# Kernel optimization log

Hardware: AMD Instinct MI355X
Metric: run time of the kernel (lower is better)

The kernel has to match this reference:

```python
"""One inference step (prompt group + sample group) of a 2-layer hybrid causal decoder trunk.

Each layer is post-norm with DeepNorm residual scaling:
  x1 = LayerNorm(ALPHA * x  + Mixer(x))
  x2 = LayerNorm(ALPHA * x1 + ConvFFN(x1))
Mixer: ONE combined input projection of x whose columns are partitioned into
  [z (D_INNER) | xBC (D_INNER + 2*N_GROUPS*D_STATE) | dt (N_HEADS) | pool input (D_POOL) | gate logits (2*D_MODEL)].
  Branch A: Mamba-2 SSD (grouped B/C, depthwise causal conv width 4 on x/B/C, chunked
            state-space-duality scan, D skip, SiLU(z)-gated grouped RMSNorm), projected D_INNER -> D_MODEL.
  Branch B: multi-scale causal pooling (4 channel groups, trailing means over 2/4/8/16 positions
            via cumulative sums, minus the token), per-group linear map, per-channel scale (D_MODEL wide).
  Merge: sigmoid(gate_A) * A + sigmoid(gate_B) * B, then ONE output projection.
ConvFFN: up-projection to [gate|value], depthwise causal conv width 3, silu(gate)*value, down-projection.

Inputs:
  x_prompt        (BATCH, SEQ, D_MODEL)           positions 0..SEQ-1, no prior state
  x_sample        (DEC_BATCH, DEC_SEQ, D_MODEL)   positions PAST_LEN..PAST_LEN+DEC_SEQ-1
  state_ssm       (DEPTH, DEC_BATCH, N_HEADS, HEAD_DIM, D_STATE)   SSD recurrent state
  state_ssd_conv  (DEPTH, DEC_BATCH, CONV_K-1, CONV_DIM)           last pre-conv x/B/C rows
  state_pool      (DEPTH, DEC_BATCH, POOL_BUF, D_POOL)             last 15 pooling-input rows
  state_ffn_conv  (DEPTH, DEC_BATCH, FFN_K-1, 2*D_FF)              last 2 up-projected FFN rows
  followed by the layer weights (leading DEPTH axis).
Outputs (tuple):
  y_prompt (BATCH, SEQ, D_MODEL), y_sample (DEC_BATCH, DEC_SEQ, D_MODEL),
  new_ssm_prompt (DEPTH, BATCH, N_HEADS, HEAD_DIM, D_STATE), new_ssd_conv_prompt (DEPTH, BATCH, CONV_K-1, CONV_DIM),
  new_pool_prompt (DEPTH, BATCH, POOL_BUF, D_POOL), new_ffn_conv_prompt (DEPTH, BATCH, FFN_K-1, 2*D_FF),
  new_ssm_sample (DEPTH, DEC_BATCH, N_HEADS, HEAD_DIM, D_STATE), new_ssd_conv_sample (DEPTH, DEC_BATCH, CONV_K-1, CONV_DIM),
  new_pool_sample (DEPTH, DEC_BATCH, POOL_BUF, D_POOL), new_ffn_conv_sample (DEPTH, DEC_BATCH, FFN_K-1, 2*D_FF)
"""
import math
import jax, jax.numpy as jnp
from jax import lax

D_MODEL = 2048
BATCH = 4
SEQ = 2048
DEPTH = 2
DEC_BATCH = 128
DEC_SEQ = 1
PAST_LEN = 16384

HEAD_DIM = 64
D_INNER = 2 * D_MODEL
N_HEADS = D_INNER // HEAD_DIM
N_GROUPS = 8
D_STATE = 128
CONV_K = 4
CONV_DIM = D_INNER + 2 * N_GROUPS * D_STATE
CHUNK = 128
D_POOL = D_MODEL
POOL_WINDOWS = (2, 4, 8, 16)
POOL_GROUPS = len(POOL_WINDOWS)
POOL_GC = D_POOL // POOL_GROUPS
POOL_BUF = max(POOL_WINDOWS) - 1
D_FF = 5504
FFN_K = 3
D_IN_TOTAL = D_INNER + CONV_DIM + N_HEADS + D_POOL + 2 * D_MODEL
IN_SPLITS = (D_INNER, D_INNER + CONV_DIM, D_INNER + CONV_DIM + N_HEADS,
             D_INNER + CONV_DIM + N_HEADS + D_POOL)
ALPHA = (2 * DEPTH) ** 0.25
BETA = (8 * DEPTH) ** -0.25
LN_EPS = 1e-5
RMS_EPS = 1e-5


def layer_norm(x, g, b):
    xf = x.astype(jnp.float32)
    mu = jnp.mean(xf, axis=-1, keepdims=True)
    var = jnp.mean(jnp.square(xf - mu), axis=-1, keepdims=True)
    y = (xf - mu) * lax.rsqrt(var + LN_EPS) * g.astype(jnp.float32) + b.astype(jnp.float32)
    return y.astype(x.dtype)


def gated_rmsnorm(y, z, w):
    v = y.astype(jnp.float32) * jax.nn.silu(z.astype(jnp.float32))
    shp = v.shape
    v = v.reshape(shp[:-1] + (N_GROUPS, shp[-1] // N_GROUPS))
    v = v * lax.rsqrt(jnp.mean(jnp.square(v), axis=-1, keepdims=True) + RMS_EPS)
    return v.reshape(shp) * w.astype(jnp.float32)


def causal_dwconv(u, buf, w, b):
    """Depthwise causal conv. u (b,l,c), buf (b,K-1,c) previous rows, w (K,c), b (c)."""
    k = w.shape[0]
    l = u.shape[1]
    ext = jnp.concatenate([buf.astype(u.dtype), u], axis=1)
    y = b
    for j in range(k):
        y = y + ext[:, j:j + l] * w[j]
    return y, ext[:, -(k - 1):]


def ssd_scan(xs, dt, a, bm, cm, s0):
    """Chunked SSD scan (exact per-token causal).
    xs (b,l,h,p), dt (b,l,h) f32, a (h) negative, bm/cm (b,l,g,n), s0 (b,h,p,n)."""
    bsz, l, h, p = xs.shape
    g, n = bm.shape[2], bm.shape[3]
    r = h // g
    q = min(CHUNK, l)
    nc = -(-l // q)
    pad = nc * q - l
    if pad:
        pw4 = ((0, 0), (0, pad), (0, 0), (0, 0))
        xs = jnp.pad(xs, pw4)
        bm = jnp.pad(bm, pw4)
        cm = jnp.pad(cm, pw4)
        dt = jnp.pad(dt, ((0, 0), (0, pad), (0, 0)))
    xs = xs.astype(jnp.float32).reshape(bsz, nc, q, g, r, p)
    dt = dt.reshape(bsz, nc, q, g, r)
    bm = bm.astype(jnp.float32).reshape(bsz, nc, q, g, n)
    cm = cm.astype(jnp.float32).reshape(bsz, nc, q, g, n)
    a_cum = jnp.cumsum(dt * a.reshape(g, r), axis=2)
    xdt = xs * dt[..., None]
    causal = jnp.tril(jnp.ones((q, q), dtype=bool))[:, :, None, None]
    seg = a_cum[:, :, :, None] - a_cum[:, :, None]
    decay = jnp.where(causal, jnp.exp(jnp.where(causal, seg, 0.0)), 0.0)
    cb = jnp.einsum('bcign,bcjgn->bcijg', cm, bm)
    y_diag = jnp.einsum('bcijgr,bcjgrp->bcigrp', cb[..., None] * decay, xdt)
    end_decay = jnp.exp(a_cum[:, :, -1:] - a_cum)
    chunk_states = jnp.einsum('bcjgn,bcjgrp->bcgrpn', bm, xdt * end_decay[..., None])
    chunk_decay = jnp.exp(a_cum[:, :, -1])

    def step(s, inp):
        st, dc = inp
        return s * dc[..., None, None] + st, s

    s_init = s0.astype(jnp.float32).reshape(bsz, g, r, p, n)
    s_final, s_prev = lax.scan(step, s_init,
                               (jnp.moveaxis(chunk_states, 1, 0), jnp.moveaxis(chunk_decay, 1, 0)))
    s_prev = jnp.moveaxis(s_prev, 0, 1)
    y_off = jnp.einsum('bcign,bcgrpn->bcigrp', cm, s_prev) * jnp.exp(a_cum)[..., None]
    y = (y_diag + y_off).reshape(bsz, nc * q, h, p)[:, :l]
    return y, s_final.reshape(bsz, h, p, n)


def pool_mix(u, buf, start_pos, w_pool, scale):
    """Multi-scale trailing mean pooling minus identity. u (b,l,D_POOL), buf (b,POOL_BUF,D_POOL)."""
    bsz, l, c = u.shape
    pb = buf.shape[1]
    ext = jnp.concatenate([buf.astype(u.dtype), u], axis=1)
    cs = jnp.concatenate([jnp.zeros((bsz, 1, c), jnp.float32),
                          jnp.cumsum(ext.astype(jnp.float32), axis=1)], axis=1)
    end = cs[:, pb + 1:]
    pos = start_pos + jnp.arange(l)
    means = []
    for gi, win in enumerate(POOL_WINDOWS):
        sl = slice(gi * POOL_GC, (gi + 1) * POOL_GC)
        win_sum = end[..., sl] - cs[:, pb + 1 - win: pb + 1 - win + l, sl]
        cnt = jnp.minimum(win, pos + 1).astype(jnp.float32)
        means.append(win_sum / cnt[None, :, None])
    pooled = jnp.concatenate(means, axis=-1) - u.astype(jnp.float32)
    pooled = pooled.reshape(bsz, l, POOL_GROUPS, POOL_GC)
    out = jnp.einsum('blgc,gcd->blgd', pooled, w_pool.astype(jnp.float32)).reshape(bsz, l, c)
    out = out * scale.astype(jnp.float32)
    return out.astype(u.dtype), ext[:, -pb:]


def layer(x, s_ssm, s_conv, s_pool, s_ffn, start_pos, lw):
    (w_in, b_gate, conv_w, conv_b, dt_bias, a_log, d_skip, norm_w, w_br, w_pool, pool_scale,
     w_out, ln1_g, ln1_b, w_up, fconv_w, fconv_b, w_down, ln2_g, ln2_b) = lw
    bsz, l, _ = x.shape
    proj = x @ w_in
    z, xbc, dt_raw, pool_in, gate_raw = jnp.split(proj, IN_SPLITS, axis=-1)
    xbc, new_conv = causal_dwconv(xbc, s_conv, conv_w, conv_b)
    xbc = jax.nn.silu(xbc)
    xs, bm, cm = jnp.split(xbc, (D_INNER, D_INNER + N_GROUPS * D_STATE), axis=-1)
    xs = xs.reshape(bsz, l, N_HEADS, HEAD_DIM)
    bm = bm.reshape(bsz, l, N_GROUPS, D_STATE)
    cm = cm.reshape(bsz, l, N_GROUPS, D_STATE)
    dt = jax.nn.softplus(dt_raw.astype(jnp.float32) + dt_bias.astype(jnp.float32))
    a = -jnp.exp(a_log.astype(jnp.float32))
    y, new_ssm = ssd_scan(xs, dt, a, bm, cm, s_ssm)
    y = y + d_skip.astype(jnp.float32)[:, None] * xs.astype(jnp.float32)
    y = gated_rmsnorm(y.reshape(bsz, l, D_INNER), z, norm_w).astype(x.dtype)
    y_a = y @ w_br
    y_b, new_pool = pool_mix(pool_in, s_pool, start_pos, w_pool, pool_scale)
    g_a, g_b = jnp.split(jax.nn.sigmoid(gate_raw + b_gate), 2, axis=-1)
    mix = (g_a * y_a + g_b * y_b) @ w_out
    x1 = layer_norm(ALPHA * x + mix, ln1_g, ln1_b)
    h, new_ffn = causal_dwconv(x1 @ w_up, s_ffn, fconv_w, fconv_b)
    hg, hv = jnp.split(h, 2, axis=-1)
    x2 = layer_norm(ALPHA * x1 + (jax.nn.silu(hg) * hv) @ w_down, ln2_g, ln2_b)
    return x2, new_ssm.astype(x.dtype), new_conv, new_pool, new_ffn


def setup_inputs(seed: int = 0) -> dict:
    key = jax.random.key(seed)
    ks = jax.random.split(key, 32)
    f32 = jnp.float32
    nrm = lambda k, shp, s: jax.random.normal(k, shp, f32) * s
    dt0 = jnp.exp(jax.random.uniform(ks[10], (DEPTH, N_HEADS), f32)
                  * (math.log(0.1) - math.log(0.001)) + math.log(0.001))
    return {
        "x_prompt": nrm(ks[0], (BATCH, SEQ, D_MODEL), 1.0),
        "x_sample": nrm(ks[1], (DEC_BATCH, DEC_SEQ, D_MODEL), 1.0),
        "state_ssm": nrm(ks[2], (DEPTH, DEC_BATCH, N_HEADS, HEAD_DIM, D_STATE), 0.1),
        "state_ssd_conv": nrm(ks[3], (DEPTH, DEC_BATCH, CONV_K - 1, CONV_DIM), 1.0),
        "state_pool": nrm(ks[4], (DEPTH, DEC_BATCH, POOL_BUF, D_POOL), 1.0),
        "state_ffn_conv": nrm(ks[5], (DEPTH, DEC_BATCH, FFN_K - 1, 2 * D_FF), 1.0),
        "w_in": nrm(ks[6], (DEPTH, D_MODEL, D_IN_TOTAL), D_MODEL ** -0.5),
        "b_gate": nrm(ks[7], (DEPTH, 2 * D_MODEL), 0.02),
        "conv_w": nrm(ks[8], (DEPTH, CONV_K, CONV_DIM), CONV_K ** -0.5),
        "conv_b": nrm(ks[9], (DEPTH, CONV_DIM), 0.02),
        "dt_bias": jnp.log(jnp.expm1(dt0)),
        "a_log": jnp.log(jax.random.uniform(ks[11], (DEPTH, N_HEADS), f32, 1.0, 16.0)),
        "d_skip": 1.0 + nrm(ks[12], (DEPTH, N_HEADS), 0.02),
        "ssd_norm_w": 1.0 + nrm(ks[13], (DEPTH, D_INNER), 0.02),
        "w_ssd_branch": nrm(ks[14], (DEPTH, D_INNER, D_MODEL), D_INNER ** -0.5),
        "w_pool": nrm(ks[15], (DEPTH, POOL_GROUPS, POOL_GC, POOL_GC), POOL_GC ** -0.5),
        "pool_scale": 1.0 + nrm(ks[16], (DEPTH, D_POOL), 0.1),
        "w_out": nrm(ks[17], (DEPTH, D_MODEL, D_MODEL), BETA * D_MODEL ** -0.5),
        "ln1_g": 1.0 + nrm(ks[18], (DEPTH, D_MODEL), 0.02),
        "ln1_b": nrm(ks[19], (DEPTH, D_MODEL), 0.02),
        "w_up": nrm(ks[20], (DEPTH, D_MODEL, 2 * D_FF), D_MODEL ** -0.5),
        "ffn_conv_w": nrm(ks[21], (DEPTH, FFN_K, 2 * D_FF), FFN_K ** -0.5),
        "ffn_conv_b": nrm(ks[22], (DEPTH, 2 * D_FF), 0.02),
        "w_down": nrm(ks[23], (DEPTH, D_FF, D_MODEL), BETA * D_FF ** -0.5),
        "ln2_g": 1.0 + nrm(ks[24], (DEPTH, D_MODEL), 0.02),
        "ln2_b": nrm(ks[25], (DEPTH, D_MODEL), 0.02),
    }


def reference(x_prompt, x_sample, state_ssm, state_ssd_conv, state_pool, state_ffn_conv,
              w_in, b_gate, conv_w, conv_b, dt_bias, a_log, d_skip, ssd_norm_w, w_ssd_branch,
              w_pool, pool_scale, w_out, ln1_g, ln1_b, w_up, ffn_conv_w, ffn_conv_b, w_down,
              ln2_g, ln2_b):
    yp, ys = x_prompt, x_sample
    bp = x_prompt.shape[0]
    dtp = x_prompt.dtype
    p_ssm, p_conv, p_pool, p_ffn = [], [], [], []
    s_ssm, s_conv, s_pool, s_ffn = [], [], [], []
    for i in range(DEPTH):
        lw = (w_in[i], b_gate[i], conv_w[i], conv_b[i], dt_bias[i], a_log[i], d_skip[i],
              ssd_norm_w[i], w_ssd_branch[i], w_pool[i], pool_scale[i], w_out[i],
              ln1_g[i], ln1_b[i], w_up[i], ffn_conv_w[i], ffn_conv_b[i], w_down[i],
              ln2_g[i], ln2_b[i])
        yp, a1, a2, a3, a4 = layer(
            yp,
            jnp.zeros((bp, N_HEADS, HEAD_DIM, D_STATE), dtp),
            jnp.zeros((bp, CONV_K - 1, CONV_DIM), dtp),
            jnp.zeros((bp, POOL_BUF, D_POOL), dtp),
            jnp.zeros((bp, FFN_K - 1, 2 * D_FF), dtp),
            0, lw)
        ys, b1, b2, b3, b4 = layer(ys, state_ssm[i], state_ssd_conv[i], state_pool[i],
                                   state_ffn_conv[i], PAST_LEN, lw)
        p_ssm.append(a1); p_conv.append(a2); p_pool.append(a3); p_ffn.append(a4)
        s_ssm.append(b1); s_conv.append(b2); s_pool.append(b3); s_ffn.append(b4)
    return (yp, ys,
            jnp.stack(p_ssm), jnp.stack(p_conv), jnp.stack(p_pool), jnp.stack(p_ffn),
            jnp.stack(s_ssm), jnp.stack(s_conv), jnp.stack(s_pool), jnp.stack(s_ffn))
```

## Files before the change

kernel.hip:

```cpp
#include <hip/hip_runtime.h>
#include <cstdio>
#include <cstdint>
namespace pg8 {
#define PG8_LAS __attribute__((address_space(3)))
typedef unsigned short bf16_t;
typedef short bf16x8 __attribute__((ext_vector_type(8)));
typedef float f32x4 __attribute__((ext_vector_type(4)));
typedef unsigned u32x4 __attribute__((ext_vector_type(4)));
constexpr int BM = 256, BK = 64, HALF = 128, HTB = HALF * BK * 2  , STAGE_BYTES = 8 * HTB, NXCD = 8, WGM = 8;

__host__ __device__ __forceinline__ int lds_byte(int r, int c) { const int st = (r >> 4) * 2 + (c >> 5), rr = r & 15, cc = c & 31, ob = rr * 64 + cc * 2; return st * 1024 + (ob ^ (((ob >> 9) & 1) << 5)); }
__host__ __device__ __forceinline__ void stage_rc(int b, int& R, int& C) { const int st = b / 1024, sb = b % 1024, swz = sb ^ (((sb >> 9) & 1) << 5); R = (st >> 1) * 16 + swz / 64; C = (st & 1) * 32 + (swz % 64) / 2; }
__host__ __device__ __forceinline__ int perm32(int rho) { const int n = rho >> 4, i = rho & 15; return 8 * (i >> 2) + 4 * n + (i & 3); }

struct Unit { int pm, pn; };
struct Gemm { const bf16_t* A; const bf16_t* Bt; int M, N, K, lda, ldb, agdiv, agstride; };

struct StaticOrder {
    int nM, nN, nwg, G, c;
    __host__ __device__ void init(int M, int N, int G_, int c_) { nM = M / BM; nN = N / BM; nwg = nM * nN; G = G_; c = c_; }
    __host__ __device__ bool next(int i, Unit& u) const {
        const long L = (long)i * G + c; if (L >= nwg) return false;
        int wgid = (int)L; { const int q = nwg / NXCD, r = nwg % NXCD, xcd = wgid % NXCD, off = wgid / NXCD; wgid = (xcd < r ? xcd * (q + 1) : r * (q + 1) + (xcd - r) * q) + off; }
        const int nig = WGM * nN, gid = wgid / nig, fm = gid * WGM, gsz = (nM - fm) < WGM ? (nM - fm) : WGM;
        u.pm = fm + ((wgid % nig) % gsz); u.pn = (wgid % nig) / gsz; return true;
    }
    __device__ __forceinline__ void a_ready(const Unit&) const {}
    __device__ __forceinline__ void done(const Unit&) const {}
};

__device__ __forceinline__ unsigned cvt_pk_bf16(float lo, float hi) { unsigned r; asm volatile("v_cvt_pk_bf16_f32 %0, %1, %2" : "=v"(r) : "v"(lo), "v"(hi)); return r; }
typedef float f32x2 __attribute__((ext_vector_type(2)));
__device__ __forceinline__ f32x2 gelu_pk(f32x2 v) {
    const f32x2 av = __builtin_elementwise_abs(v), d = av * 0.2316418882f + 1.0f;
    f32x2 t; t.x = __builtin_amdgcn_rcpf(d.x); t.y = __builtin_amdgcn_rcpf(d.y);
    f32x2 q = t * 0.5307027145f + (-0.7265760135f); q = q * t + 0.7107068705f; q = q * t + (-0.142248368f); q = q * t + 0.127414796f; q = q * t;
    const f32x2 s = (v * v) * (-0.72134752044f);
    f32x2 e; e.x = __builtin_amdgcn_exp2f(s.x); e.y = __builtin_amdgcn_exp2f(s.y);
    const f32x2 m = v * (q * e), r = v - m;
    f32x2 o; o.x = v.x < 0.f ? m.x : r.x; o.y = v.y < 0.f ? m.y : r.y; return o;
}

template <int ACT  > struct EpiBf16 {
    static constexpr bool PERM = true, AFTER_DRAIN = false; static_assert(ACT == 0 || ACT == 1, "EpiBf16: ACT is 0 (none) or 1 (gelu_pk)");
    bf16_t* O; int ldc; const float* bias; int split_cols; size_t split_stride; float scale0;
    __device__ __forceinline__ void operator()(const f32x4 (&acc)[2][2][4][2], const Unit& u, int wr, int wc, int fr, int fq) const {
        const int row0 = u.pm * BM + wr * 64 + fr; int colt = u.pn * BM; bf16_t* base = O;
        float sc = 1.f; if (split_cols) { const int t = colt / split_cols; base += (size_t)t * split_stride; colt -= t * split_cols; if (t == 0) sc = scale0; }
        const int col0 = colt + wc * 32 + 8 * fq, bcol0 = u.pn * BM + wc * 32 + 8 * fq;
        f32x4 bv[2][2];
#pragma unroll
        for (int bj = 0; bj < 2; ++bj)
#pragma unroll
            for (int n = 0; n < 2; ++n) bv[bj][n] = bias ? *(const f32x4*)(bias + bcol0 + bj * HALF + 4 * n) : (f32x4){0.f, 0.f, 0.f, 0.f};
#pragma unroll
        for (int ai = 0; ai < 2; ++ai)
#pragma unroll
            for (int m = 0; m < 4; ++m) { bf16_t* rowp = base + (size_t)(row0 + ai * HALF + m * 16) * ldc + col0;
#pragma unroll
                for (int bj = 0; bj < 2; ++bj) { f32x4 v0 = acc[ai][bj][m][0] + bv[bj][0], v1 = acc[ai][bj][m][1] + bv[bj][1];
                    if (ACT == 1) { f32x2 a = gelu_pk((f32x2){v0[0], v0[1]}), b = gelu_pk((f32x2){v0[2], v0[3]}), c = gelu_pk((f32x2){v1[0], v1[1]}), d = gelu_pk((f32x2){v1[2], v1[3]});
                        v0 = (f32x4){a.x, a.y, b.x, b.y}; v1 = (f32x4){c.x, c.y, d.x, d.y}; }
                    v0 = v0 * sc; v1 = v1 * sc; u32x4 w; w.x = cvt_pk_bf16(v0[0], v0[1]); w.y = cvt_pk_bf16(v0[2], v0[3]); w.z = cvt_pk_bf16(v1[0], v1[1]); w.w = cvt_pk_bf16(v1[2], v1[3]);
                    *(u32x4*)(rowp + bj * HALF) = w; } }
    }
};

template <class Epi, class Sched, bool ALIGN_EPI = false, bool SP2 = false>
__device__ __forceinline__ void gemm_phase(PG8_LAS unsigned char* lds, const Gemm g, const Sched& S, const Epi& E, const int tid) {
    const int wid = __builtin_amdgcn_readfirstlane(tid >> 6), lane = tid & 63, wr = wid >> 2, wc = wid & 3, fr = lane & 15, fq = lane >> 4;
    const int K = g.K, nt = K / BK;
    unsigned voffA[2], voffB[2];
#pragma unroll
    for (int i = 0; i < 2; ++i) { int R, C; stage_rc(tid * 16 + i * 8192, R, C); const int Rb = Epi::PERM ? ((R & ~31) + perm32(R & 31)) : R;
        voffA[i] = (unsigned)(R * g.lda + C) * 2u; voffB[i] = (unsigned)(Rb * g.ldb + C) * 2u; }
    const size_t kstep = (size_t)(BK * 2);
    const size_t hstepA = (size_t)HALF * g.lda * 2, hstepB = (size_t)HALF * g.ldb * 2;
    const size_t tstepA = 2 * hstepA, tstepB = 2 * hstepB;
    const unsigned ldsw = (unsigned)wid * 1024u;
    const int aoff = lds_byte(wr * 64 + fr, fq * 8), boff = lds_byte(wc * 32 + fr, fq * 8);
#define PG8_SA(b, h) (((b) * 2 + (h)) * HTB)
#define PG8_SB(b, h) ((4 + (b) * 2 + (h)) * HTB)
#define PG8_STAGE(bufoff, gbase, voff) do { _Pragma("unroll") for (int _i = 0; _i < 2; ++_i) \
        __builtin_amdgcn_global_load_lds((const unsigned*)((const char*)(gbase) + (voff)[_i]), (PG8_LAS unsigned*)(lds + (bufoff) + ldsw + _i * 8192), 16, 0, 0); } while (0)
#define PG8_LDA(dst, b, h) do { _Pragma("unroll") for (int m = 0; m < 4; ++m) _Pragma("unroll") for (int k = 0; k < 2; ++k) dst[m][k] = *(const PG8_LAS bf16x8*)(lds + PG8_SA(b, h) + aoff + m * 2048 + k * 1024); } while (0)
#define PG8_LDB(dst, b, h) do { _Pragma("unroll") for (int n = 0; n < 2; ++n) _Pragma("unroll") for (int k = 0; k < 2; ++k) dst[n][k] = *(const PG8_LAS bf16x8*)(lds + PG8_SB(b, h) + boff + n * 2048 + k * 1024); } while (0)
#define PG8_MMA(ai, bj, At, Bt) do { __builtin_amdgcn_s_setprio(1); _Pragma("unroll") for (int m = 0; m < 4; ++m) _Pragma("unroll") for (int n = 0; n < 2; ++n) _Pragma("unroll") for (int k = 0; k < 2; ++k) \
        acc[ai][bj][m][n] = __builtin_amdgcn_mfma_f32_16x16x32_bf16(Bt[n][k], At[m][k], acc[ai][bj][m][n], 0, 0, 0); __builtin_amdgcn_s_setprio(0); } while (0)
#define PG8_WAIT_V(n) asm volatile("s_waitcnt vmcnt(" #n ")" ::: "memory")
#define PG8_WAIT_L(n) asm volatile("s_waitcnt lgkmcnt(" #n ")" ::: "memory")
#define PG8_BAR __builtin_amdgcn_s_barrier()
#define PG8_SCHED __builtin_amdgcn_sched_barrier(0)
    Unit cur, nxt; int ui = 0;
    if (!S.next(0, cur)) return;
    f32x4 acc[2][2][4][2];
#pragma unroll
    for (int a = 0; a < 2; ++a)
#pragma unroll
        for (int b = 0; b < 2; ++b)
#pragma unroll
            for (int m = 0; m < 4; ++m)
#pragma unroll
                for (int n = 0; n < 2; ++n) acc[a][b][m][n] = (f32x4){0.f, 0.f, 0.f, 0.f};
    bf16x8 At[4][2], B0[2][2], B1[2][2];
    const char* cA = (const char*)g.A + (size_t)cur.pm * tstepA + (size_t)((cur.pn / g.agdiv) * g.agstride) * 2; const char* cB = (const char*)g.Bt + (size_t)cur.pn * tstepB;
    S.a_ready(cur);
    if constexpr (SP2) {
        PG8_STAGE(PG8_SB(0, 0), cB, voffB); PG8_STAGE(PG8_SB(0, 1), cB + hstepB, voffB); PG8_STAGE(PG8_SA(0, 0), cA, voffA); PG8_STAGE(PG8_SA(0, 1), cA + hstepA, voffA);
        if (wr == 1) PG8_BAR;
        PG8_WAIT_V(2); PG8_BAR;
        PG8_STAGE(PG8_SB(1, 0), cB + kstep, voffB); PG8_STAGE(PG8_SA(1, 0), cA + kstep, voffA); PG8_STAGE(PG8_SB(1, 1), cB + hstepB + kstep, voffB);
        PG8_WAIT_V(6); PG8_BAR;
    } else {
        PG8_STAGE(PG8_SB(0, 0), cB, voffB); PG8_STAGE(PG8_SA(0, 0), cA, voffA); PG8_STAGE(PG8_SB(0, 1), cB + hstepB, voffB); PG8_STAGE(PG8_SA(0, 1), cA + hstepA, voffA);
        if (wr == 1) PG8_BAR;
        PG8_WAIT_V(4); PG8_BAR;
        PG8_STAGE(PG8_SB(1, 0), cB + kstep, voffB); PG8_STAGE(PG8_SA(1, 0), cA + kstep, voffA); PG8_STAGE(PG8_SB(1, 1), cB + hstepB + kstep, voffB);
        PG8_WAIT_V(6); PG8_BAR;
    }
    for (;;) {
        const bool has_next = S.next(ui + 1, nxt);
        const char* nA = has_next ? (const char*)g.A + (size_t)nxt.pm * tstepA + (size_t)((nxt.pn / g.agdiv) * g.agstride) * 2 : cA; const char* nB = has_next ? (const char*)g.Bt + (size_t)nxt.pn * tstepB : cB;
        for (int t = 0; t < nt; t += 2) {
            const bool last = (t == nt - 2);
            const char* a1 = cA + (size_t)(t + 1) * kstep;
            const char* a2 = last ? nA : cA + (size_t)(t + 2) * kstep; const char* b2 = last ? nB : cB + (size_t)(t + 2) * kstep;
            const char* a3 = a2 + kstep; const char* b3 = b2 + kstep;
            if (last && has_next) S.a_ready(nxt);
            if constexpr (SP2) {
            PG8_LDB(B0, 0, 0); PG8_LDB(B1, 0, 1); PG8_SCHED; PG8_LDA(At, 0, 0); PG8_STAGE(PG8_SA(1, 1), a1 + hstepA, voffA);
            PG8_WAIT_V(8); PG8_WAIT_L(0); PG8_BAR; PG8_MMA(0, 0, At, B0); PG8_MMA(0, 1, At, B1); PG8_BAR; PG8_SCHED;
            PG8_LDA(At, 0, 1); PG8_STAGE(PG8_SB(0, 0), b2, voffB); PG8_STAGE(PG8_SB(0, 1), b2 + hstepB, voffB); PG8_STAGE(PG8_SA(0, 0), a2, voffA);
            PG8_WAIT_V(8); PG8_WAIT_L(0); PG8_BAR; PG8_MMA(1, 0, At, B0); PG8_MMA(1, 1, At, B1); PG8_BAR; PG8_SCHED;
            PG8_LDB(B0, 1, 0); PG8_LDB(B1, 1, 1); PG8_SCHED; PG8_LDA(At, 1, 0); PG8_STAGE(PG8_SA(0, 1), a2 + hstepA, voffA);
            PG8_WAIT_V(8); PG8_WAIT_L(0); PG8_BAR; PG8_MMA(0, 0, At, B0); PG8_MMA(0, 1, At, B1); PG8_BAR; PG8_SCHED;
            PG8_LDA(At, 1, 1); PG8_STAGE(PG8_SB(1, 0), b3, voffB); PG8_STAGE(PG8_SB(1, 1), b3 + hstepB, voffB); PG8_STAGE(PG8_SA(1, 0), a3, voffA);
            PG8_WAIT_V(8); PG8_WAIT_L(0); PG8_BAR; PG8_MMA(1, 0, At, B0); PG8_MMA(1, 1, At, B1); PG8_BAR; PG8_SCHED;
            } else {
            PG8_LDB(B0, 0, 0); PG8_SCHED; PG8_LDA(At, 0, 0); PG8_STAGE(PG8_SA(1, 1), a1 + hstepA, voffA);
            PG8_WAIT_L(8); PG8_BAR; PG8_WAIT_L(0); PG8_MMA(0, 0, At, B0); PG8_BAR; PG8_SCHED;
            PG8_LDB(B1, 0, 1); PG8_STAGE(PG8_SB(0, 0), b2, voffB);
            PG8_BAR; PG8_WAIT_L(0); PG8_MMA(0, 1, At, B1); PG8_BAR;
            PG8_LDA(At, 0, 1); PG8_STAGE(PG8_SA(0, 0), a2, voffA);
            PG8_BAR; PG8_WAIT_L(0); PG8_MMA(1, 0, At, B0); PG8_BAR; PG8_SCHED;
            PG8_STAGE(PG8_SB(0, 1), b2 + hstepB, voffB);
            PG8_WAIT_V(6); PG8_BAR; PG8_MMA(1, 1, At, B1); PG8_BAR;
            PG8_LDB(B0, 1, 0); PG8_SCHED; PG8_LDA(At, 1, 0); PG8_STAGE(PG8_SA(0, 1), a2 + hstepA, voffA);
            PG8_WAIT_L(8); PG8_BAR; PG8_WAIT_L(0); PG8_MMA(0, 0, At, B0); PG8_BAR; PG8_SCHED;
            PG8_LDB(B1, 1, 1); PG8_STAGE(PG8_SB(1, 0), b3, voffB);
            PG8_BAR; PG8_WAIT_L(0); PG8_MMA(0, 1, At, B1); PG8_BAR;
            PG8_LDA(At, 1, 1); PG8_STAGE(PG8_SA(1, 0), a3, voffA);
            PG8_BAR; PG8_WAIT_L(0); PG8_MMA(1, 0, At, B0); PG8_BAR; PG8_SCHED;
            PG8_STAGE(PG8_SB(1, 1), b3 + hstepB, voffB);
            PG8_WAIT_V(6); PG8_BAR; PG8_MMA(1, 1, At, B1); PG8_BAR;
            }
        }
        if constexpr (ALIGN_EPI) { if (wr == 0) PG8_BAR; }
        if constexpr (!Epi::AFTER_DRAIN) { E(acc, cur, wr, wc, fr, fq); S.done(cur); }
        if (!has_next) break;
#pragma unroll
        for (int a = 0; a < 2; ++a)
#pragma unroll
            for (int b = 0; b < 2; ++b)
#pragma unroll
                for (int m = 0; m < 4; ++m)
#pragma unroll
                    for (int n = 0; n < 2; ++n) acc[a][b][m][n] = (f32x4){0.f, 0.f, 0.f, 0.f};
        cur = nxt; cA = nA; cB = nB; ++ui;
        if constexpr (ALIGN_EPI) { if (wr == 1) PG8_BAR; }
    }
    PG8_WAIT_V(0);
    if constexpr (!ALIGN_EPI) { if (wr == 0) PG8_BAR; }
    PG8_BAR;
    if constexpr (Epi::AFTER_DRAIN) { E.fused(acc, cur, wr, wc, fr, fq, lds, wid, lane); S.done(cur); }
#undef PG8_SA
#undef PG8_SB
#undef PG8_STAGE
#undef PG8_LDA
#undef PG8_LDB
#undef PG8_MMA
#undef PG8_WAIT_V
#undef PG8_WAIT_L
#undef PG8_BAR
#undef PG8_SCHED
}
}
constexpr int DM = 2048, NB = 4, SEQ = 2048, DEPTH = 2, NDEC = 128;
constexpr int MP = NB * SEQ;
constexpr int MT = MP + NDEC;
constexpr int DI = 4096, NH = 64, HD = 64, NG = 8, DS = 128, CD = 6144;
constexpr int DP = 2048, PB = 15, DFF = 5504, DIN = 16448, NPROJ = 16384;
constexpr int OFF_Z = 0, OFF_XBC = 4096, OFF_DT = 10240, OFF_POOL = 10304, OFF_GATE = 12352;
constexpr int PC_Z = 0, PC_XBC = 4096, PC_POOL = 10240, PC_GATE = 12288;
constexpr float ALPHA = 1.4142135623730951f;
constexpr float LN_EPS = 1e-5f, RMS_EPS = 1e-5f;
constexpr int NWAVES = 8;

constexpr size_t O_YP = 0;
constexpr size_t O_YS = O_YP + (size_t)NB * SEQ * DM;
constexpr size_t O_SSM_P = O_YS + (size_t)NDEC * DM;
constexpr size_t O_CONV_P = O_SSM_P + (size_t)DEPTH * NB * NH * HD * DS;
constexpr size_t O_POOL_P = O_CONV_P + (size_t)DEPTH * NB * 3 * CD;
constexpr size_t O_FFN_P = O_POOL_P + (size_t)DEPTH * NB * PB * DP;
constexpr size_t O_SSM_S = O_FFN_P + (size_t)DEPTH * NB * 2 * 2 * DFF;
constexpr size_t O_CONV_S = O_SSM_S + (size_t)DEPTH * NDEC * NH * HD * DS;
constexpr size_t O_POOL_S = O_CONV_S + (size_t)DEPTH * NDEC * 3 * CD;
constexpr size_t O_FFN_S = O_POOL_S + (size_t)DEPTH * NDEC * PB * DP;
constexpr size_t O_END = O_FFN_S + (size_t)DEPTH * NDEC * 2 * 2 * DFF;

constexpr size_t MiB = 1u << 20;
constexpr size_t WS_CTL = 0, CTL_ZERO_BYTES = 1 * MiB;
constexpr size_t WL_WIN = 0, WL_WBR = 65 * MiB, WL_WPOOL = 81 * MiB, WL_WOUT = 83 * MiB, WL_WUP = 91 * MiB, WL_WDOWN = 134 * MiB, WL_SIZE = 156 * MiB;
constexpr size_t WS_W = 1 * MiB;
constexpr size_t WS_XB = WS_W + 2 * WL_SIZE;
constexpr size_t WS_XF = WS_XB + 33 * MiB;
constexpr size_t WS_PROJ = WS_XF + 65 * MiB;
constexpr size_t WS_DT = WS_PROJ + 260 * MiB;
constexpr size_t WS_V = WS_DT + 3 * MiB;
constexpr size_t WS_SSQ = WS_V + 65 * MiB;
constexpr size_t WS_YN = WS_SSQ + 3 * MiB;
constexpr size_t WS_POOLED = WS_YN + 65 * MiB;
constexpr size_t WS_YB = WS_POOLED + 33 * MiB;
constexpr size_t WS_MIX = WS_YB + 33 * MiB;
constexpr size_t WS_U = WS_MIX + 33 * MiB;
constexpr size_t WS_X1F = WS_U + 65 * MiB;
constexpr size_t WS_X1B = WS_X1F + 65 * MiB;
constexpr size_t WS_HPRE = WS_X1B + 33 * MiB;
constexpr size_t WS_HACT = WS_HPRE + 175 * MiB;
constexpr size_t WS_END = WS_HACT + 88 * MiB;
static_assert((size_t)DIN * DM * 2 <= 65 * MiB && (size_t)2 * DFF * DM * 2 <= 43 * MiB && (size_t)DM * DFF * 2 <= 22 * MiB, "weight map");
static_assert((size_t)MT * NPROJ * 2 <= 260 * MiB && (size_t)MT * DI * 2 <= 65 * MiB && (size_t)MT * DM * 4 <= 65 * MiB && (size_t)MT * DM * 2 <= 33 * MiB, "act map");
static_assert((size_t)MT * 2 * DFF * 2 <= 175 * MiB && (size_t)MT * DFF * 2 <= 88 * MiB && (size_t)MT * 64 * 4 <= 3 * MiB, "act map 2");
constexpr int CW_BAR = 4096;

constexpr int LDS_BYTES = 156 * 1024;
constexpr int MISC_OFF = 152 * 1024;

#define GAS __attribute__((address_space(1)))
#define LAS __attribute__((address_space(3)))
typedef unsigned short bf16;
typedef unsigned v4u __attribute__((ext_vector_type(4)));
typedef unsigned v2u __attribute__((ext_vector_type(2)));
typedef float f32x4 __attribute__((ext_vector_type(4)));
typedef short bf16x8 __attribute__((ext_vector_type(8)));
typedef short bf16x4 __attribute__((ext_vector_type(4)));
#define LDS_WAIT() asm volatile("s_waitcnt lgkmcnt(0)" ::: "memory")
#define VM_WAIT() asm volatile("s_waitcnt vmcnt(0)" ::: "memory")
__device__ __forceinline__ unsigned pk2(float lo, float hi) { return pg8::cvt_pk_bf16(lo, hi); }
__device__ __forceinline__ float bflo(unsigned u) { return __builtin_bit_cast(float, u << 16); }
__device__ __forceinline__ float bfhi(unsigned u) { return __builtin_bit_cast(float, u & 0xffff0000u); }
__device__ __forceinline__ float bf1(bf16 u) { return __builtin_bit_cast(float, (unsigned)u << 16); }
__device__ __forceinline__ f32x4 bf4(v2u u) { return (f32x4){bflo(u.x), bfhi(u.x), bflo(u.y), bfhi(u.y)}; }
__device__ __forceinline__ v2u pk4(f32x4 v) { v2u r; r.x = pk2(v[0], v[1]); r.y = pk2(v[2], v[3]); return r; }
__device__ __forceinline__ float siluf(float x) { return x / (1.f + __expf(-x)); }
__device__ __forceinline__ float sigmf(float x) { return 1.f / (1.f + __expf(-x)); }
__device__ __forceinline__ float softplusf(float x) { return x > 20.f ? x : log1pf(expf(x)); }
__device__ __forceinline__ float wave_sum(float v) {
#pragma unroll
    for (int o = 1; o < 64; o <<= 1) v += __shfl_xor(v, o);
    return v;
}

#define XB_TMO      128
#define XB_XCNT(j)  (256  + 64 * (j))
#define XB_XSUB(j)  (1280 + 64 * (j))
#define XB_XGEN(j)  (2304 + 64 * (j))
#define XB_TOP      3328
#define XB_TOPGEN   3392
#define XCD_BAR_WORDS 3456
#define XB_SPIN_CAP (1u << 18)

__device__ __forceinline__ unsigned xb_ld(unsigned* p)              { return __hip_atomic_load(p, __ATOMIC_RELAXED, __HIP_MEMORY_SCOPE_AGENT); }
__device__ __forceinline__ unsigned xb_add(unsigned* p, unsigned v) { return __hip_atomic_fetch_add(p, v, __ATOMIC_RELAXED, __HIP_MEMORY_SCOPE_AGENT); }
__device__ __forceinline__ unsigned xb_xcc_id() { return (unsigned)__builtin_amdgcn_s_getreg((3 << 11) | 20) & 0xFu; }
#define XB_SPIN(cond, bar) do { unsigned _sp = 0; while (cond) { __builtin_amdgcn_s_sleep(1); \
    if ((++_sp & 255u) == 0u) { if (xb_ld(&(bar)[XB_TMO])) break; if (_sp > XB_SPIN_CAP) { atomicAdd(&(bar)[XB_TMO], 1u); break; } } } } while (0)

struct XcdBarrier {
    unsigned* bar; unsigned x;
    volatile LAS unsigned* st;
};

__device__ __forceinline__ XcdBarrier xcd_barrier_post(unsigned* bar, volatile LAS unsigned* st) {
    XcdBarrier b; b.bar = bar; b.x = xb_xcc_id(); b.st = st;
    if (threadIdx.x == 0) (void)xb_add(&bar[XB_XCNT(b.x)], 1u);
    return b;
}
__device__ __forceinline__ void xcd_barrier_complete(unsigned* bar, unsigned x, unsigned& nloc, unsigned& nx) {
    const unsigned G = gridDim.x * gridDim.y * gridDim.z;
    unsigned sum, cnt, mine, sp = 0u;
    for (;;) {
        sum = 0u; cnt = 0u; mine = 0u;
#pragma unroll
        for (unsigned j = 0; j < 16; ++j) { const unsigned c = xb_ld(&bar[XB_XCNT(j)]); sum += c; cnt += (c > 0u) ? 1u : 0u; mine = (j == x) ? c : mine; }
        if (sum == G) break;
        __builtin_amdgcn_s_sleep(1);
        if ((++sp & 255u) == 0u) { if (xb_ld(&bar[XB_TMO])) break; if (sp > XB_SPIN_CAP) { atomicAdd(&bar[XB_TMO], 1u); break; } }
    }
    nloc = mine > 0u ? mine : 1u; nx = cnt > 0u ? cnt : 1u;
}

__device__ __forceinline__ void xcd_barrier(const XcdBarrier& b) {
    asm volatile("s_waitcnt vmcnt(0)" ::: "memory");
    __syncthreads();
    if (threadIdx.x == 0) {
        unsigned* bar = b.bar;
        __builtin_amdgcn_s_waitcnt(0);
        unsigned nloc = b.st[0], nx = b.st[1];
        if (nloc == 0u) { xcd_barrier_complete(bar, b.x, nloc, nx); b.st[0] = nloc; b.st[1] = nx; }
        const unsigned old = xb_add(&bar[XB_XSUB(b.x)], 1u);
        const unsigned gen = old / nloc;
        if (old + 1u == (gen + 1u) * nloc) {
            __builtin_amdgcn_fence(__ATOMIC_RELEASE, "agent");
            asm volatile("s_waitcnt vmcnt(0)" ::: "memory");
            const unsigned og = xb_add(&bar[XB_TOP], 1u);
            const unsigned tg = og / nx;
            if (og + 1u == (tg + 1u) * nx) xb_add(&bar[XB_TOPGEN], 1u);
            else XB_SPIN(xb_ld(&bar[XB_TOPGEN]) == tg, bar);
            __builtin_amdgcn_fence(__ATOMIC_ACQUIRE, "agent");
            xb_add(&bar[XB_XGEN(b.x)], 1u);
            asm volatile("s_waitcnt vmcnt(0)" ::: "memory");
        } else {
            XB_SPIN(xb_ld(&bar[XB_XGEN(b.x)]) == gen, bar);
            __builtin_amdgcn_fence(__ATOMIC_ACQUIRE, "agent");
            asm volatile("s_waitcnt vmcnt(0)" ::: "memory");
        }
    }
    __syncthreads();
}


struct RowSrc { const float* p; const float* s; __device__ __forceinline__ const float* at(int row) const { return row < MP ? p + (size_t)row * DM : s + (size_t)(row - MP) * DM; } };

template <class F> struct Epi4 {
    static constexpr bool PERM = false, AFTER_DRAIN = false; F f;
    __device__ __forceinline__ void operator()(const pg8::f32x4 (&acc)[2][2][4][2], const pg8::Unit& u, int wr, int wc, int fr, int fq) const {
        const int row0 = u.pm * 256 + wr * 64 + fr, col0 = u.pn * 256 + wc * 32 + 4 * fq;
#pragma unroll
        for (int ai = 0; ai < 2; ++ai)
#pragma unroll
            for (int m = 0; m < 4; ++m)
#pragma unroll
                for (int bj = 0; bj < 2; ++bj)
#pragma unroll
                    for (int n = 0; n < 2; ++n) f(row0 + ai * 128 + m * 16, col0 + bj * 128 + n * 16, acc[ai][bj][m][n]);
    }
};
struct FProj { bf16* PROJ; float* DT;
    __device__ __forceinline__ void operator()(int row, int col, f32x4 v) const {
        if (col < NPROJ) *(v2u*)(PROJ + (size_t)row * NPROJ + col) = pk4(v);
        else *(f32x4*)(DT + (size_t)row * 64 + (col - NPROJ)) = v; } };
struct FYb { const float* scale; bf16* YB;
    __device__ __forceinline__ void operator()(int row, int col, f32x4 v) const {
        const f32x4 s = *(const f32x4*)(scale + col); *(v2u*)(YB + (size_t)row * DM + col) = pk4(v * s); } };
struct FMix { const bf16* PROJ; const float* bg; const bf16* YB; bf16* MIX;
    __device__ __forceinline__ void operator()(int row, int col, f32x4 v) const {
        const f32x4 ga = bf4(*(const v2u*)(PROJ + (size_t)row * NPROJ + PC_GATE + col)) + *(const f32x4*)(bg + col);
        const f32x4 gb = bf4(*(const v2u*)(PROJ + (size_t)row * NPROJ + PC_GATE + DM + col)) + *(const f32x4*)(bg + DM + col);
        const f32x4 yb = bf4(*(const v2u*)(YB + (size_t)row * DM + col));
        f32x4 o;
#pragma unroll
        for (int e = 0; e < 4; ++e) o[e] = sigmf(ga[e]) * v[e] + sigmf(gb[e]) * yb[e];
        *(v2u*)(MIX + (size_t)row * DM + col) = pk4(o); } };
struct FRes { RowSrc x; float* U;
    __device__ __forceinline__ void operator()(int row, int col, f32x4 v) const {
        const f32x4 xr = *(const f32x4*)(x.at(row) + col); *(f32x4*)(U + (size_t)row * DM + col) = xr * ALPHA + v; } };
struct FBf { bf16* O; int ldc;
    __device__ __forceinline__ void operator()(int row, int col, f32x4 v) const { *(v2u*)(O + (size_t)row * ldc + col) = pk4(v); } };

template <int NT, class F>
__device__ __forceinline__ void skinny_unit(LAS unsigned char* lds, const bf16* A, int lda, const bf16* Bt, int ldb, int K, int row0, int col0, const F& f, int wave, int lane) {
    const int l15 = lane & 15, g4 = lane >> 4;
    f32x4 acc[8][NT];
#pragma unroll
    for (int rt = 0; rt < 8; ++rt)
#pragma unroll
        for (int ct = 0; ct < NT; ++ct) acc[rt][ct] = (f32x4){0.f, 0.f, 0.f, 0.f};
    const int nsteps = K / 32;
    const bf16* ap = A + (size_t)l15 * lda + 8 * g4;
    const bf16* bp = Bt + (size_t)l15 * ldb + 8 * g4;
#pragma unroll 2
    for (int s = wave; s < nsteps; s += 8) {
        bf16x8 af[8], bfr[NT];
#pragma unroll
        for (int rt = 0; rt < 8; ++rt) af[rt] = *(const bf16x8*)(ap + (size_t)rt * 16 * lda + 32 * s);
#pragma unroll
        for (int ct = 0; ct < NT; ++ct) bfr[ct] = *(const bf16x8*)(bp + (size_t)ct * 16 * ldb + 32 * s);
#pragma unroll
        for (int rt = 0; rt < 8; ++rt)
#pragma unroll
            for (int ct = 0; ct < NT; ++ct) acc[rt][ct] = __builtin_amdgcn_mfma_f32_16x16x32_bf16(bfr[ct], af[rt], acc[rt][ct], 0, 0, 0);
    }
    constexpr int PITCH = 16 * NT * 4 + 16, SLOT = 128 * PITCH, NBATCH = (NT == 4) ? 2 : 1, WPB = 8 / NBATCH;
    f32x4 r[NT];
#pragma unroll
    for (int ct = 0; ct < NT; ++ct) r[ct] = (f32x4){0.f, 0.f, 0.f, 0.f};
#pragma unroll
    for (int batch = 0; batch < NBATCH; ++batch) {
        if (wave / WPB == batch) {
#pragma unroll
            for (int rt = 0; rt < 8; ++rt)
#pragma unroll
                for (int ct = 0; ct < NT; ++ct) *(LAS f32x4*)(lds + (wave % WPB) * SLOT + (16 * rt + l15) * PITCH + (16 * ct + 4 * g4) * 4) = acc[rt][ct];
        }
        __syncthreads();
#pragma unroll
        for (int slot = 0; slot < WPB; ++slot)
#pragma unroll
            for (int ct = 0; ct < NT; ++ct) r[ct] += *(const LAS f32x4*)(lds + slot * SLOT + (16 * wave + l15) * PITCH + (16 * ct + 4 * g4) * 4);
        __syncthreads();
    }
#pragma unroll
    for (int ct = 0; ct < NT; ++ct) f(row0 + 16 * wave + l15, col0 + 16 * ct + 4 * g4, r[ct]);
}

__device__ __forceinline__ void transpose_item(const float* src, int lds_, int col0, int K, bf16* dst, int drow0, const float* kscale, int ntn, int item, LAS float* scr, int lane) {
    const int kb = item / ntn, nb = item % ntn, k0 = 64 * kb, n0 = 64 * nb;
    f32x4 v[16];
#pragma unroll
    for (int i = 0; i < 16; ++i) { const int kr = 4 * i + (lane >> 4); v[i] = *(const f32x4*)(src + (size_t)(k0 + kr) * lds_ + col0 + n0 + 4 * (lane & 15)); }
    if (kscale) {
#pragma unroll
        for (int i = 0; i < 16; ++i) v[i] = v[i] * kscale[k0 + 4 * i + (lane >> 4)];
    }
#pragma unroll
    for (int i = 0; i < 16; ++i) { LAS float* d = scr + (4 * i + (lane >> 4)) * 65 + 4 * (lane & 15); d[0] = v[i][0]; d[1] = v[i][1]; d[2] = v[i][2]; d[3] = v[i][3]; }
    LDS_WAIT(); asm volatile("" ::: "memory");
    const int c = lane & 7;
#pragma unroll
    for (int j = 0; j < 8; ++j) { const int n = (lane >> 3) + 8 * j; const LAS float* s = scr + (8 * c) * 65 + n;
        v4u o; o.x = pk2(s[0 * 65], s[1 * 65]); o.y = pk2(s[2 * 65], s[3 * 65]); o.z = pk2(s[4 * 65], s[5 * 65]); o.w = pk2(s[6 * 65], s[7 * 65]);
        *(v4u*)(dst + (size_t)(drow0 + n0 + n) * K + k0 + 8 * c) = o; }
    LDS_WAIT(); asm volatile("" ::: "memory");
}

struct Args { const float* in[26]; float* out; unsigned char* ws; int ph_lo, ph_hi; };
__device__ __forceinline__ const Args& fresh_args() {
    auto p = __builtin_amdgcn_kernarg_segment_ptr();
    asm volatile("" : "+s"(p));
    return *(const Args*)p;
}

__device__ __forceinline__ void p0_prologue(const Args& a, LAS unsigned char* lds, int gw, int NGW, int gt, int NGT, int wave, int lane) {
    LAS float* scr = (LAS float*)(lds + wave * 16640);
    constexpr int I_INA = 32 * 160, I_INB = 32 * 1, I_INC = 32 * 96, I_BR = 64 * 32, I_PL = 8 * 8, I_OUT = 32 * 32, I_UP = 32 * 172, I_DN = 86 * 32;
    constexpr int PER_LAYER = I_INA + I_INB + I_INC + I_BR + 4 * I_PL + I_OUT + I_UP + I_DN;
    for (int it = gw; it < 2 * PER_LAYER; it += NGW) {
        const int l = it / PER_LAYER; int r = it % PER_LAYER;
        unsigned char* wl = a.ws + WS_W + (size_t)l * WL_SIZE;
        const float* w_in = a.in[6] + (size_t)l * DM * DIN;
        if (r < I_INA) { transpose_item(w_in, DIN, 0, DM, (bf16*)(wl + WL_WIN), 0, nullptr, 160, r, scr, lane); continue; } r -= I_INA;
        if (r < I_INB) { transpose_item(w_in, DIN, OFF_DT, DM, (bf16*)(wl + WL_WIN), NPROJ, nullptr, 1, r, scr, lane); continue; } r -= I_INB;
        if (r < I_INC) { transpose_item(w_in, DIN, OFF_POOL, DM, (bf16*)(wl + WL_WIN), PC_POOL, nullptr, 96, r, scr, lane); continue; } r -= I_INC;
        if (r < I_BR) { transpose_item(a.in[14] + (size_t)l * DI * DM, DM, 0, DI, (bf16*)(wl + WL_WBR), 0, a.in[13] + (size_t)l * DI, 32, r, scr, lane); continue; } r -= I_BR;
        if (r < 4 * I_PL) { const int g = r / I_PL; transpose_item(a.in[15] + ((size_t)l * 4 + g) * 512 * 512, 512, 0, 512, (bf16*)(wl + WL_WPOOL), g * 512, nullptr, 8, r % I_PL, scr, lane); continue; } r -= 4 * I_PL;
        if (r < I_OUT) { transpose_item(a.in[17] + (size_t)l * DM * DM, DM, 0, DM, (bf16*)(wl + WL_WOUT), 0, nullptr, 32, r, scr, lane); continue; } r -= I_OUT;
        if (r < I_UP) { transpose_item(a.in[20] + (size_t)l * DM * 2 * DFF, 2 * DFF, 0, DM, (bf16*)(wl + WL_WUP), 0, nullptr, 172, r, scr, lane); continue; } r -= I_UP;
        transpose_item(a.in[23] + (size_t)l * DFF * DM, DM, 0, DFF, (bf16*)(wl + WL_WDOWN), 0, nullptr, 32, r, scr, lane);
    }
    bf16* XB = (bf16*)(a.ws + WS_XB);
    for (int i = gt; i < MT * (DM / 8); i += NGT) {
        const int row = i / (DM / 8), c8 = (i % (DM / 8)) * 8;
        const float* src = (row < MP ? a.in[0] + (size_t)row * DM : a.in[1] + (size_t)(row - MP) * DM) + c8;
        const f32x4 v0 = *(const f32x4*)src, v1 = *(const f32x4*)(src + 4);
        v4u o; o.x = pk2(v0[0], v0[1]); o.y = pk2(v0[2], v0[3]); o.z = pk2(v1[0], v1[1]); o.w = pk2(v1[2], v1[3]);
        *(v4u*)(XB + (size_t)row * DM + c8) = o;
    }
}

constexpr int SP = 272;
constexpr int L_CM = 0, L_BM = 128 * SP, L_BWT = 2 * 128 * SP, L_XT = 3 * 128 * SP, L_SB = L_XT + 64 * SP, L_DTV = L_SB + 64 * SP, L_ACUM = L_DTV + 512, L_SSD_END = L_ACUM + 512;
static_assert(L_SSD_END <= MISC_OFF, "SSD LDS map");

__device__ __forceinline__ void conv_pair_run(const bf16* projseq  , int pcol  , int t0  ,
                                              const float* cw  , const float* cb, int wcol  , float (&o0)[8], float (&o1)[8]) {
    float v0[11], v1[11];
#pragma unroll
    for (int k = 0; k < 11; ++k) { const int t = t0 - 3 + k; unsigned u = 0u; if (t >= 0) u = *(const unsigned*)(projseq + (size_t)t * NPROJ + pcol); v0[k] = bflo(u); v1[k] = bfhi(u); }
    float w0[4], w1[4];
#pragma unroll
    for (int j = 0; j < 4; ++j) { const float2 w = *(const float2*)(cw + (size_t)j * CD + wcol); w0[j] = w.x; w1[j] = w.y; }
    const float2 bb = *(const float2*)(cb + wcol);
#pragma unroll
    for (int e = 0; e < 8; ++e) {
        float y0 = bb.x, y1 = bb.y;
#pragma unroll
        for (int j = 0; j < 4; ++j) { y0 = fmaf(w0[j], v0[e + j], y0); y1 = fmaf(w1[j], v1[e + j], y1); }
        o0[e] = siluf(y0); o1[e] = siluf(y1);
    }
}

__device__ __forceinline__ void ssd_prompt_unit(const Args& a, LAS unsigned char* lds, int l, int b, int h, int tid, int wave, int lane) {
    const bf16* PROJ = (const bf16*)(a.ws + WS_PROJ); const float* DT = (const float*)(a.ws + WS_DT);
    bf16* V = (bf16*)(a.ws + WS_V); float* SSQ = (float*)(a.ws + WS_SSQ);
    const float* cw = a.in[8] + (size_t)l * 4 * CD; const float* cb = a.in[9] + (size_t)l * CD;
    const float a_h = -expf(a.in[11][l * NH + h]), dtb = a.in[10][l * NH + h], Dh = a.in[12][l * NH + h];
    const int g = h >> 3, l15 = lane & 15, g4 = lane >> 4;
    const bf16* projseq = PROJ + (size_t)b * SEQ * NPROJ;
    LAS float* dtv = (LAS float*)(lds + L_DTV); LAS float* acum = (LAS float*)(lds + L_ACUM);
    f32x4 sacc[4];
#pragma unroll
    for (int pt = 0; pt < 4; ++pt) sacc[pt] = (f32x4){0.f, 0.f, 0.f, 0.f};
    for (int i = tid; i < 64 * SP / 4; i += 512) ((LAS unsigned*)(lds + L_SB))[i] = 0u;
    for (int c = 0; c < SEQ / 128; ++c) {
        const int tc = c * 128;
        if (wave == 0) {
            const float d0 = softplusf(DT[(size_t)(b * SEQ + tc + 2 * lane) * 64 + h] + dtb), d1 = softplusf(DT[(size_t)(b * SEQ + tc + 2 * lane + 1) * 64 + h] + dtb);
            const float a0 = d0 * a_h, a1 = d1 * a_h; float s = a0 + a1;
#pragma unroll
            for (int o = 1; o < 64; o <<= 1) { const float t = __shfl_up(s, o); if (lane >= o) s += t; }
            dtv[2 * lane] = d0; dtv[2 * lane + 1] = d1; acum[2 * lane] = s - a1; acum[2 * lane + 1] = s;
        }
        __syncthreads();
        const float aend = acum[127];
        {
            const int cp = tid & 31, rn = tid >> 5; float o0[8], o1[8];
            conv_pair_run(projseq, PC_XBC + h * HD + 2 * cp, tc + 8 * rn, cw, cb, h * HD + 2 * cp, o0, o1);
            v4u w0, w1; w0.x = pk2(o0[0], o0[1]); w0.y = pk2(o0[2], o0[3]); w0.z = pk2(o0[4], o0[5]); w0.w = pk2(o0[6], o0[7]);
            w1.x = pk2(o1[0], o1[1]); w1.y = pk2(o1[2], o1[3]); w1.z = pk2(o1[4], o1[5]); w1.w = pk2(o1[6], o1[7]);
            *(LAS v4u*)(lds + L_XT + (2 * cp) * SP + 16 * rn) = w0; *(LAS v4u*)(lds + L_XT + (2 * cp + 1) * SP + 16 * rn) = w1;
        }
#pragma unroll
        for (int k = 0; k < 2; ++k) {
            const int idx = tid + 512 * k, cp = idx & 63, rn = idx >> 6; float o0[8], o1[8];
            conv_pair_run(projseq, PC_XBC + DI + g * DS + 2 * cp, tc + 8 * rn, cw, cb, DI + g * DS + 2 * cp, o0, o1);
            float wj[8];
#pragma unroll
            for (int e = 0; e < 8; ++e) { const int j = 8 * rn + e; wj[e] = dtv[j] * __expf(aend - acum[j]); }
#pragma unroll
            for (int e = 0; e < 8; ++e) *(LAS unsigned*)(lds + L_BM + (8 * rn + e) * SP + 4 * cp) = pk2(o0[e], o1[e]);
            v4u w0, w1; w0.x = pk2(o0[0] * wj[0], o0[1] * wj[1]); w0.y = pk2(o0[2] * wj[2], o0[3] * wj[3]); w0.z = pk2(o0[4] * wj[4], o0[5] * wj[5]); w0.w = pk2(o0[6] * wj[6], o0[7] * wj[7]);
            w1.x = pk2(o1[0] * wj[0], o1[1] * wj[1]); w1.y = pk2(o1[2] * wj[2], o1[3] * wj[3]); w1.z = pk2(o1[4] * wj[4], o1[5] * wj[5]); w1.w = pk2(o1[6] * wj[6], o1[7] * wj[7]);
            *(LAS v4u*)(lds + L_BWT + (2 * cp) * SP + 16 * rn) = w0; *(LAS v4u*)(lds + L_BWT + (2 * cp + 1) * SP + 16 * rn) = w1;
        }
#pragma unroll
        for (int k = 0; k < 2; ++k) {
            const int idx = tid + 512 * k, cp = idx & 63, rn = idx >> 6; float o0[8], o1[8];
            conv_pair_run(projseq, PC_XBC + DI + NG * DS + g * DS + 2 * cp, tc + 8 * rn, cw, cb, DI + NG * DS + g * DS + 2 * cp, o0, o1);
#pragma unroll
            for (int e = 0; e < 8; ++e) *(LAS unsigned*)(lds + L_CM + (8 * rn + e) * SP + 4 * cp) = pk2(o0[e], o1[e]);
        }
        __syncthreads();
        {
            const int w = wave;
            bf16x8 cf[4];
#pragma unroll
            for (int ks = 0; ks < 4; ++ks) cf[ks] = *(const LAS bf16x8*)(lds + L_CM + (16 * w + l15) * SP + (32 * ks + 8 * g4) * 2);
            const float ai = acum[16 * w + l15];
            f32x4 gt[8];
#pragma unroll
            for (int jt = 0; jt < 8; ++jt) {
                gt[jt] = (f32x4){0.f, 0.f, 0.f, 0.f};
                if (jt <= w) {
                    f32x4 acc = (f32x4){0.f, 0.f, 0.f, 0.f};
#pragma unroll
                    for (int ks = 0; ks < 4; ++ks) { const bf16x8 bfr = *(const LAS bf16x8*)(lds + L_BM + (16 * jt + l15) * SP + (32 * ks + 8 * g4) * 2);
                        acc = __builtin_amdgcn_mfma_f32_16x16x32_bf16(bfr, cf[ks], acc, 0, 0, 0); }
                    const f32x4 aj = *(const LAS f32x4*)(acum + 16 * jt + 4 * g4), dj = *(const LAS f32x4*)(dtv + 16 * jt + 4 * g4);
#pragma unroll
                    for (int e = 0; e < 4; ++e) { const bool ok = (16 * jt + 4 * g4 + e) <= (16 * w + l15); gt[jt][e] = ok ? acc[e] * __expf(ai - aj[e]) * dj[e] : 0.f; }
                }
            }
            f32x4 ya[4];
            const float eai = __expf(ai);
#pragma unroll
            for (int pt = 0; pt < 4; ++pt) {
                f32x4 acc = (f32x4){0.f, 0.f, 0.f, 0.f};
#pragma unroll
                for (int ks = 0; ks < 4; ++ks) { const bf16x8 sf = *(const LAS bf16x8*)(lds + L_SB + (16 * pt + l15) * SP + (32 * ks + 8 * g4) * 2);
                    acc = __builtin_amdgcn_mfma_f32_16x16x32_bf16(sf, cf[ks], acc, 0, 0, 0); }
                ya[pt] = acc * eai;
            }
#pragma unroll
            for (int s = 0; s < 4; ++s) {
                if (2 * s <= w) {
                    bf16x8 mf; { const v2u lo = pk4(gt[2 * s]), hi = pk4(gt[2 * s + 1]); v4u m; m.x = lo.x; m.y = lo.y; m.z = hi.x; m.w = hi.y; mf = __builtin_bit_cast(bf16x8, m); }
#pragma unroll
                    for (int pt = 0; pt < 4; ++pt) {
                        const v2u lo = *(const LAS v2u*)(lds + L_XT + (16 * pt + l15) * SP + (32 * s + 4 * g4) * 2), hi = *(const LAS v2u*)(lds + L_XT + (16 * pt + l15) * SP + (32 * s + 16 + 4 * g4) * 2);
                        v4u x; x.x = lo.x; x.y = lo.y; x.z = hi.x; x.w = hi.y;
                        ya[pt] = __builtin_amdgcn_mfma_f32_16x16x32_bf16(__builtin_bit_cast(bf16x8, x), mf, ya[pt], 0, 0, 0);
                    }
                }
            }
            const size_t r = (size_t)b * SEQ + tc + 16 * w + l15;
            float ss = 0.f;
#pragma unroll
            for (int pt = 0; pt < 4; ++pt) {
                const f32x4 z = bf4(*(const v2u*)(PROJ + r * NPROJ + PC_Z + h * HD + 16 * pt + 4 * g4));
                f32x4 v;
#pragma unroll
                for (int e = 0; e < 4; ++e) { const float xv = bf1(*(const LAS bf16*)(lds + L_XT + (16 * pt + 4 * g4 + e) * SP + (16 * w + l15) * 2));
                    v[e] = (ya[pt][e] + Dh * xv) * siluf(z[e]); ss += v[e] * v[e]; }
                *(v2u*)(V + r * DI + h * HD + 16 * pt + 4 * g4) = pk4(v);
            }
            ss += __shfl_xor(ss, 16); ss += __shfl_xor(ss, 32);
            if (g4 == 0) SSQ[r * 64 + h] = ss;
        }
        __syncthreads();
        {
            const float dec = __expf(aend);
#pragma unroll
            for (int pt = 0; pt < 4; ++pt) sacc[pt] = sacc[pt] * dec;
#pragma unroll
            for (int ks = 0; ks < 4; ++ks) {
                const bf16x8 bw = *(const LAS bf16x8*)(lds + L_BWT + (16 * wave + l15) * SP + (32 * ks + 8 * g4) * 2);
#pragma unroll
                for (int pt = 0; pt < 4; ++pt) { const bf16x8 xf = *(const LAS bf16x8*)(lds + L_XT + (16 * pt + l15) * SP + (32 * ks + 8 * g4) * 2);
                    sacc[pt] = __builtin_amdgcn_mfma_f32_16x16x32_bf16(bw, xf, sacc[pt], 0, 0, 0); }
            }
#pragma unroll
            for (int pt = 0; pt < 4; ++pt) *(LAS v2u*)(lds + L_SB + (16 * pt + l15) * SP + (16 * wave + 4 * g4) * 2) = pk4(sacc[pt]);
        }
        __syncthreads();
    }
    float* so = a.out + O_SSM_P + (((size_t)l * NB + b) * NH + h) * HD * DS;
#pragma unroll
    for (int pt = 0; pt < 4; ++pt) *(f32x4*)(so + (size_t)(16 * pt + l15) * DS + 16 * wave + 4 * g4) = sacc[pt];
}

__device__ __forceinline__ f32x4 conv_vec4_dec(const float* stc  , const bf16* prow  , const float* cw, const float* cb, int ch) {
    f32x4 y = *(const f32x4*)(cb + ch);
#pragma unroll
    for (int j = 0; j < 3; ++j) y += *(const f32x4*)(cw + (size_t)j * CD + ch) * *(const f32x4*)(stc + (size_t)j * CD + ch);
    y += *(const f32x4*)(cw + (size_t)3 * CD + ch) * bf4(*(const v2u*)(prow + PC_XBC + ch));
    f32x4 o;
#pragma unroll
    for (int e = 0; e < 4; ++e) o[e] = siluf(y[e]);
    return o;
}
__device__ __forceinline__ void ssd_decode_pair(const Args& a, int l, int s, int h, int lane) {
    const bf16* PROJ = (const bf16*)(a.ws + WS_PROJ); const float* DT = (const float*)(a.ws + WS_DT);
    bf16* V = (bf16*)(a.ws + WS_V); float* SSQ = (float*)(a.ws + WS_SSQ);
    const float* cw = a.in[8] + (size_t)l * 4 * CD; const float* cb = a.in[9] + (size_t)l * CD;
    const float a_h = -expf(a.in[11][l * NH + h]), dtb = a.in[10][l * NH + h], Dh = a.in[12][l * NH + h];
    const int g = h >> 3, r = MP + s, n4 = 4 * (lane & 31);
    const float* stc = a.in[3] + ((size_t)l * NDEC + s) * 3 * CD;
    const bf16* prow = PROJ + (size_t)r * NPROJ;
    float xc;
    { const int ch = h * HD + lane; float y = cb[ch];
#pragma unroll
      for (int j = 0; j < 3; ++j) y = fmaf(cw[(size_t)j * CD + ch], stc[(size_t)j * CD + ch], y);
      y = fmaf(cw[(size_t)3 * CD + ch], bf1(prow[PC_XBC + ch]), y); xc = siluf(y); }
    const f32x4 B4 = conv_vec4_dec(stc, prow, cw, cb, DI + g * DS + n4);
    const f32x4 C4 = conv_vec4_dec(stc, prow, cw, cb, DI + NG * DS + g * DS + n4);
    const float dt = softplusf(DT[(size_t)r * 64 + h] + dtb), dA = __expf(dt * a_h);
    const float* sin = a.in[2] + (((size_t)l * NDEC + s) * NH + h) * HD * DS;
    float* sout = a.out + O_SSM_S + (((size_t)l * NDEC + s) * NH + h) * HD * DS;
    float yv = 0.f;
#pragma unroll 8
    for (int it = 0; it < 32; ++it) {
        const int p = it + (lane & 32);
        f32x4 S4 = *(const f32x4*)(sin + (size_t)p * DS + n4);
        const float xp = __shfl(xc, p);
        S4 = S4 * dA + B4 * (dt * xp);
        float part = (C4[0] * S4[0] + C4[1] * S4[1]) + (C4[2] * S4[2] + C4[3] * S4[3]);
        *(f32x4*)(sout + (size_t)p * DS + n4) = S4;
#pragma unroll
        for (int o = 1; o < 32; o <<= 1) part += __shfl_xor(part, o);
        if ((lane & 31) == it) yv = part;
    }
    const float z = bf1(prow[PC_Z + h * HD + lane]);
    const float v = (yv + Dh * xc) * siluf(z);
    const float ss = wave_sum(v * v);
    if (lane == 0) SSQ[(size_t)r * 64 + h] = ss;
    V[(size_t)r * DI + h * HD + lane] = (bf16)(pk2(v, 0.f) & 0xffffu);
}

__device__ __forceinline__ void phase_b2(const Args& a, int l, int gt, int NGT) {
    const bf16* PROJ = (const bf16*)(a.ws + WS_PROJ); const bf16* V = (const bf16*)(a.ws + WS_V); const float* SSQ = (const float*)(a.ws + WS_SSQ);
    bf16* YN = (bf16*)(a.ws + WS_YN); bf16* POOLED = (bf16*)(a.ws + WS_POOLED);
    for (int i = gt; i < MT * (DI / 8); i += NGT) {
        const int row = i >> 9, c8 = (i & 511) * 8, grp = c8 >> 9;
        const f32x4 q0 = *(const f32x4*)(SSQ + (size_t)row * 64 + grp * 8), q1 = *(const f32x4*)(SSQ + (size_t)row * 64 + grp * 8 + 4);
        const float rstd = rsqrtf(((q0[0] + q0[1]) + (q0[2] + q0[3]) + (q1[0] + q1[1]) + (q1[2] + q1[3])) * (1.f / 512.f) + RMS_EPS);
        const v4u u = *(const v4u*)(V + (size_t)row * DI + c8);
        v4u o; o.x = pk2(bflo(u.x) * rstd, bfhi(u.x) * rstd); o.y = pk2(bflo(u.y) * rstd, bfhi(u.y) * rstd); o.z = pk2(bflo(u.z) * rstd, bfhi(u.z) * rstd); o.w = pk2(bflo(u.w) * rstd, bfhi(u.w) * rstd);
        *(v4u*)(YN + (size_t)row * DI + c8) = o;
    }
    const float* stp = a.in[4] + (size_t)l * NDEC * PB * DP;
    float* op = a.out + O_POOL_P + (size_t)l * NB * PB * DP; float* os = a.out + O_POOL_S + (size_t)l * NDEC * PB * DP;
    for (int i = gt; i < MT * (DP / 8); i += NGT) {
        const int row = i >> 8, c8 = (i & 255) * 8, win = 2 << (c8 >> 9);
        const v4u uu = *(const v4u*)(PROJ + (size_t)row * NPROJ + PC_POOL + c8);
        float u[8] = {bflo(uu.x), bfhi(uu.x), bflo(uu.y), bfhi(uu.y), bflo(uu.z), bfhi(uu.z), bflo(uu.w), bfhi(uu.w)};
        float sum[8];
#pragma unroll
        for (int e = 0; e < 8; ++e) sum[e] = u[e];
        int cnt;
        if (row < MP) {
            const int t = row & (SEQ - 1); cnt = (t + 1 < win) ? t + 1 : win;
            for (int k = 1; k < cnt; ++k) { const v4u w = *(const v4u*)(PROJ + (size_t)(row - k) * NPROJ + PC_POOL + c8);
                sum[0] += bflo(w.x); sum[1] += bfhi(w.x); sum[2] += bflo(w.y); sum[3] += bfhi(w.y); sum[4] += bflo(w.z); sum[5] += bfhi(w.z); sum[6] += bflo(w.w); sum[7] += bfhi(w.w); }
            if (t >= SEQ - PB) { float* o = op + ((size_t)(row >> 11) * PB + (t - (SEQ - PB))) * DP + c8; *(f32x4*)o = (f32x4){u[0], u[1], u[2], u[3]}; *(f32x4*)(o + 4) = (f32x4){u[4], u[5], u[6], u[7]}; }
        } else {
            const int s = row - MP; cnt = win;
            for (int k = 1; k < win; ++k) { const float* sp = stp + ((size_t)s * PB + (PB - k)) * DP + c8; const f32x4 w0 = *(const f32x4*)sp, w1 = *(const f32x4*)(sp + 4);
                sum[0] += w0[0]; sum[1] += w0[1]; sum[2] += w0[2]; sum[3] += w0[3]; sum[4] += w1[0]; sum[5] += w1[1]; sum[6] += w1[2]; sum[7] += w1[3]; }
            for (int j = 0; j < PB - 1; ++j) { const float* sp = stp + ((size_t)s * PB + j + 1) * DP + c8; float* o = os + ((size_t)s * PB + j) * DP + c8; *(f32x4*)o = *(const f32x4*)sp; *(f32x4*)(o + 4) = *(const f32x4*)(sp + 4); }
            float* o = os + ((size_t)s * PB + PB - 1) * DP + c8; *(f32x4*)o = (f32x4){u[0], u[1], u[2], u[3]}; *(f32x4*)(o + 4) = (f32x4){u[4], u[5], u[6], u[7]};
        }
        const float inv = 1.f / (float)cnt;
        v4u o; o.x = pk2(sum[0] * inv - u[0], sum[1] * inv - u[1]); o.y = pk2(sum[2] * inv - u[2], sum[3] * inv - u[3]); o.z = pk2(sum[4] * inv - u[4], sum[5] * inv - u[5]); o.w = pk2(sum[6] * inv - u[6], sum[7] * inv - u[7]);
        *(v4u*)(POOLED + (size_t)row * DP + c8) = o;
    }
    const float* stc = a.in[3] + (size_t)l * NDEC * 3 * CD;
    float* ocp = a.out + O_CONV_P + (size_t)l * NB * 3 * CD; float* ocs = a.out + O_CONV_S + (size_t)l * NDEC * 3 * CD;
    for (int i = gt; i < (NB + NDEC) * 3 * (CD / 8); i += NGT) {
        const int c8 = (i % (CD / 8)) * 8, j = (i / (CD / 8)) % 3, q = i / (3 * (CD / 8));
        f32x4 v0, v1; float* o;
        if (q < NB) { const v4u w = *(const v4u*)(PROJ + (size_t)(q * SEQ + SEQ - 3 + j) * NPROJ + PC_XBC + c8); v0 = (f32x4){bflo(w.x), bfhi(w.x), bflo(w.y), bfhi(w.y)}; v1 = (f32x4){bflo(w.z), bfhi(w.z), bflo(w.w), bfhi(w.w)};
            o = ocp + ((size_t)q * 3 + j) * CD + c8; }
        else { const int s = q - NB; o = ocs + ((size_t)s * 3 + j) * CD + c8;
            if (j < 2) { const float* sp = stc + ((size_t)s * 3 + j + 1) * CD + c8; v0 = *(const f32x4*)sp; v1 = *(const f32x4*)(sp + 4); }
            else { const v4u w = *(const v4u*)(PROJ + (size_t)(MP + s) * NPROJ + PC_XBC + c8); v0 = (f32x4){bflo(w.x), bfhi(w.x), bflo(w.y), bfhi(w.y)}; v1 = (f32x4){bflo(w.z), bfhi(w.z), bflo(w.w), bfhi(w.w)}; } }
        *(f32x4*)o = v0; *(f32x4*)(o + 4) = v1;
    }
}

__device__ __forceinline__ void phase_ln(const float* U, const float* g, const float* b, float* outf, bf16* outb, int gw, int NGW, int lane) {
    for (int row = gw; row < MT; row += NGW) {
        const float* ur = U + (size_t)row * DM + 4 * lane;
        f32x4 v[8]; float s = 0.f;
#pragma unroll
        for (int j = 0; j < 8; ++j) { v[j] = *(const f32x4*)(ur + 256 * j); s += (v[j][0] + v[j][1]) + (v[j][2] + v[j][3]); }
        const float mean = wave_sum(s) * (1.f / DM); float q = 0.f;
#pragma unroll
        for (int j = 0; j < 8; ++j) { v[j] = v[j] - mean; q += (v[j][0] * v[j][0] + v[j][1] * v[j][1]) + (v[j][2] * v[j][2] + v[j][3] * v[j][3]); }
        const float rstd = rsqrtf(wave_sum(q) * (1.f / DM) + LN_EPS);
#pragma unroll
        for (int j = 0; j < 8; ++j) {
            const f32x4 gg = *(const f32x4*)(g + 4 * lane + 256 * j), bb = *(const f32x4*)(b + 4 * lane + 256 * j);
            const f32x4 o = v[j] * rstd * gg + bb;
            *(f32x4*)(outf + (size_t)row * DM + 4 * lane + 256 * j) = o;
            if (outb) *(v2u*)(outb + (size_t)row * DM + 4 * lane + 256 * j) = pk4(o);
        }
    }
}

__device__ __forceinline__ void ffn_taps(const float* fw, const float* fb, int col, float (&w)[3][8], float (&bias)[8]) {
#pragma unroll
    for (int j = 0; j < 3; ++j) { const f32x4 a0 = *(const f32x4*)(fw + (size_t)j * 2 * DFF + col), a1 = *(const f32x4*)(fw + (size_t)j * 2 * DFF + col + 4);
        w[j][0] = a0[0]; w[j][1] = a0[1]; w[j][2] = a0[2]; w[j][3] = a0[3]; w[j][4] = a1[0]; w[j][5] = a1[1]; w[j][6] = a1[2]; w[j][7] = a1[3]; }
    const f32x4 b0 = *(const f32x4*)(fb + col), b1 = *(const f32x4*)(fb + col + 4);
    bias[0] = b0[0]; bias[1] = b0[1]; bias[2] = b0[2]; bias[3] = b0[3]; bias[4] = b1[0]; bias[5] = b1[1]; bias[6] = b1[2]; bias[7] = b1[3];
}
__device__ __forceinline__ void ld8bf(const bf16* p, float (&v)[8]) { const v4u w = *(const v4u*)p; v[0] = bflo(w.x); v[1] = bfhi(w.x); v[2] = bflo(w.y); v[3] = bfhi(w.y); v[4] = bflo(w.z); v[5] = bfhi(w.z); v[6] = bflo(w.w); v[7] = bfhi(w.w); }
__device__ __forceinline__ void ld8f(const float* p, float (&v)[8]) { const f32x4 a0 = *(const f32x4*)p, a1 = *(const f32x4*)(p + 4); v[0] = a0[0]; v[1] = a0[1]; v[2] = a0[2]; v[3] = a0[3]; v[4] = a1[0]; v[5] = a1[1]; v[6] = a1[2]; v[7] = a1[3]; }
__device__ __forceinline__ void st8f(float* p, const float (&v)[8]) { *(f32x4*)p = (f32x4){v[0], v[1], v[2], v[3]}; *(f32x4*)(p + 4) = (f32x4){v[4], v[5], v[6], v[7]}; }
__device__ __forceinline__ void phase_e2(const Args& a, int l, int vcu, int G, int tid) {
    const bf16* HPRE = (const bf16*)(a.ws + WS_HPRE); bf16* HACT = (bf16*)(a.ws + WS_HACT);
    const float* fw = a.in[21] + (size_t)l * 3 * 2 * DFF; const float* fb = a.in[22] + (size_t)l * 2 * DFF;
    const float* stf = a.in[5] + (size_t)l * NDEC * 2 * 2 * DFF;
    float* ofp = a.out + O_FFN_P + (size_t)l * NB * 2 * 2 * DFF; float* ofs = a.out + O_FFN_S + (size_t)l * NDEC * 2 * 2 * DFF;
    for (int ch = tid; ch < DFF / 8; ch += 512) {
        const int c8 = ch * 8;
        float wg[3][8], bg_[8], wv[3][8], bv[8];
        ffn_taps(fw, fb, c8, wg, bg_); ffn_taps(fw, fb, DFF + c8, wv, bv);
        for (int rb = vcu; rb < MP / 32; rb += G) {
        const int r0 = 32 * rb, t0 = r0 & (SEQ - 1);
        float g2[8], g1[8], v2[8], v1[8];
#pragma unroll
        for (int e = 0; e < 8; ++e) { g2[e] = 0.f; g1[e] = 0.f; v2[e] = 0.f; v1[e] = 0.f; }
        if (t0 >= 2) { ld8bf(HPRE + (size_t)(r0 - 2) * 2 * DFF + c8, g2); ld8bf(HPRE + (size_t)(r0 - 2) * 2 * DFF + DFF + c8, v2);
                       ld8bf(HPRE + (size_t)(r0 - 1) * 2 * DFF + c8, g1); ld8bf(HPRE + (size_t)(r0 - 1) * 2 * DFF + DFF + c8, v1); }
        for (int i = 0; i < 32; ++i) {
            const int r = r0 + i, t = t0 + i;
            float g0[8], v0[8]; ld8bf(HPRE + (size_t)r * 2 * DFF + c8, g0); ld8bf(HPRE + (size_t)r * 2 * DFF + DFF + c8, v0);
            float o[8];
#pragma unroll
            for (int e = 0; e < 8; ++e) { const float hg = bg_[e] + wg[0][e] * g2[e] + wg[1][e] * g1[e] + wg[2][e] * g0[e], hv = bv[e] + wv[0][e] * v2[e] + wv[1][e] * v1[e] + wv[2][e] * v0[e]; o[e] = siluf(hg) * hv; }
            v4u w; w.x = pk2(o[0], o[1]); w.y = pk2(o[2], o[3]); w.z = pk2(o[4], o[5]); w.w = pk2(o[6], o[7]);
            *(v4u*)(HACT + (size_t)r * DFF + c8) = w;
            if (t >= SEQ - 2) { float* o2 = ofp + ((size_t)(r >> 11) * 2 + (t - (SEQ - 2))) * 2 * DFF; st8f(o2 + c8, g0); st8f(o2 + DFF + c8, v0); }
#pragma unroll
            for (int e = 0; e < 8; ++e) { g2[e] = g1[e]; g1[e] = g0[e]; v2[e] = v1[e]; v1[e] = v0[e]; }
        }
        }
        for (int s = vcu; s < NDEC; s += G) {
            const int r = MP + s;
            float g2[8], g1[8], v2[8], v1[8];
            const float* sp = stf + (size_t)s * 2 * 2 * DFF;
            ld8f(sp + c8, g2); ld8f(sp + DFF + c8, v2); ld8f(sp + 2 * DFF + c8, g1); ld8f(sp + 2 * DFF + DFF + c8, v1);
            float g0[8], v0[8]; ld8bf(HPRE + (size_t)r * 2 * DFF + c8, g0); ld8bf(HPRE + (size_t)r * 2 * DFF + DFF + c8, v0);
            float o[8];
#pragma unroll
            for (int e = 0; e < 8; ++e) { const float hg = bg_[e] + wg[0][e] * g2[e] + wg[1][e] * g1[e] + wg[2][e] * g0[e], hv = bv[e] + wv[0][e] * v2[e] + wv[1][e] * v1[e] + wv[2][e] * v0[e]; o[e] = siluf(hg) * hv; }
            v4u w; w.x = pk2(o[0], o[1]); w.y = pk2(o[2], o[3]); w.z = pk2(o[4], o[5]); w.w = pk2(o[6], o[7]);
            *(v4u*)(HACT + (size_t)r * DFF + c8) = w;
            float* o2 = ofs + (size_t)s * 2 * 2 * DFF; st8f(o2 + c8, g1); st8f(o2 + DFF + c8, v1); st8f(o2 + 2 * DFF + c8, g0); st8f(o2 + 2 * DFF + DFF + c8, v0);
        }
    }
}

constexpr int PH_PER_LAYER = 11, N_PHASES = 1 + DEPTH * PH_PER_LAYER;
#ifndef MK_PER_PHASE
#define MK_PER_PHASE 0
#endif

__global__ void __launch_bounds__(NWAVES * 64, 2) mega_fwd(Args args) {
    extern __shared__ __attribute__((aligned(16))) unsigned char lds_raw[];
    LAS unsigned char* lds = (LAS unsigned char*)lds_raw;
    volatile LAS unsigned* MISC = (volatile LAS unsigned*)(lds + MISC_OFF);
    const int tid = threadIdx.x, lane = tid & 63, wave = __builtin_amdgcn_readfirstlane(tid >> 6);
    const int G = gridDim.x, bx = blockIdx.x, vcu = (G % 8 == 0) ? (bx % 8) * (G / 8) + bx / 8 : bx;
    const int gw = vcu * NWAVES + wave, NGW = G * NWAVES, gt = vcu * 512 + tid, NGT = G * 512;
    for (int u = tid; u < (LDS_BYTES - MISC_OFF) / 4; u += NWAVES * 64) ((LAS unsigned*)(lds + MISC_OFF))[u] = 0u;
    __syncthreads();
    unsigned* ctl = (unsigned*)(args.ws + WS_CTL);
    XcdBarrier bar; bar.bar = ctl + CW_BAR; bar.x = 0; bar.st = nullptr;
    if (!MK_PER_PHASE) bar = xcd_barrier_post(ctl + CW_BAR, MISC + 8);
    const int lo = args.ph_lo, hi = args.ph_hi;
#define IN(k) (lo <= (k) && (k) < hi)
#define SEAM(k) do { if (!MK_PER_PHASE && IN((k) + 1)) xcd_barrier(bar); } while (0)

#define PH_IDS int tidp = tid; asm volatile("" : "+v"(tidp)); int vcup = vcu; asm volatile("" : "+s"(vcup)); const int lanep = tidp & 63, wavep = __builtin_amdgcn_readfirstlane(tidp >> 6); \
    const int gwp = vcup * NWAVES + wavep, gtp = vcup * 512 + tidp; (void)lanep; (void)wavep; (void)gwp; (void)gtp;
    if (IN(0)) { const Args& a = fresh_args(); PH_IDS p0_prologue(a, lds, gwp, NGW, gtp, NGT, wavep, lanep); SEAM(0); }

#define WSP(T, off) ((T*)(a.ws + (off)))
#define WLP(off) ((const bf16*)(a.ws + WS_W + (size_t)l * WL_SIZE + (off)))
    for (int l = 0; l < DEPTH; ++l) {
        const int P = 1 + l * PH_PER_LAYER;
        if (IN(P + 0)) {
            const Args& a = fresh_args(); PH_IDS
            bf16* XB = WSP(bf16, WS_XB); bf16* PROJ = WSP(bf16, WS_PROJ); const bf16* WIN = WLP(WL_WIN);
            { pg8::Gemm g{XB, WIN, MP, NPROJ, DM, DM, DM, 1 << 30, 0}; pg8::StaticOrder S; S.init(MP, NPROJ, G, bx);
              pg8::EpiBf16<0> E{PROJ, NPROJ, nullptr, 0, 0, 1.f};
              pg8::gemm_phase<pg8::EpiBf16<0>, pg8::StaticOrder, true, true>(lds, g, S, E, tidp); }
            __syncthreads();
            const FProj f{PROJ, WSP(float, WS_DT)};
            for (int u = vcup; u < 257 + 64; u += G) {
                if (u < 257) skinny_unit<4>(lds, XB + (size_t)MP * DM, DM, WIN + (size_t)u * 64 * DM, DM, DM, MP, 64 * u, f, wavep, lanep);
                else skinny_unit<4>(lds, XB + (size_t)(u - 257) * 128 * DM, DM, WIN + (size_t)NPROJ * DM, DM, DM, (u - 257) * 128, NPROJ, f, wavep, lanep);
            }
            SEAM(P + 0);
        }
        if (IN(P + 1)) {
            const Args& a = fresh_args(); PH_IDS
            for (int u = vcup; u < NB * NH; u += G) ssd_prompt_unit(a, lds, l, u / NH, u % NH, tidp, wavep, lanep);
            for (int q = gwp; q < NDEC * NH; q += NGW) ssd_decode_pair(a, l, q / NH, q % NH, lanep);
            SEAM(P + 1);
        }
        if (IN(P + 2)) { const Args& a = fresh_args(); PH_IDS phase_b2(a, l, gtp, NGT); SEAM(P + 2); }
        if (IN(P + 3)) {
            const Args& a = fresh_args(); PH_IDS
            const bf16* POOLED = WSP(bf16, WS_POOLED); const bf16* WPOOL = WLP(WL_WPOOL);
            const FYb f{a.in[16] + (size_t)l * DP, WSP(bf16, WS_YB)};
            { pg8::Gemm g{POOLED, WPOOL, MP, DM, 512, DP, 512, 2, 512}; pg8::StaticOrder S; S.init(MP, DM, G, bx);
              Epi4<FYb> E{f}; pg8::gemm_phase<Epi4<FYb>, pg8::StaticOrder, true, true>(lds, g, S, E, tidp); }
            __syncthreads();
            for (int u = vcup; u < 128; u += G) skinny_unit<1>(lds, POOLED + (size_t)MP * DP + (u / 32) * 512, DP, WPOOL + (size_t)u * 16 * 512, 512, 512, MP, 16 * u, f, wavep, lanep);
            SEAM(P + 3);
        }
        if (IN(P + 4)) {
            const Args& a = fresh_args(); PH_IDS
            const bf16* YN = WSP(bf16, WS_YN); const bf16* WBR = WLP(WL_WBR);
            const FMix f{WSP(bf16, WS_PROJ), a.in[7] + (size_t)l * 2 * DM, WSP(bf16, WS_YB), WSP(bf16, WS_MIX)};
            { pg8::Gemm g{YN, WBR, MP, DM, DI, DI, DI, 1 << 30, 0}; pg8::StaticOrder S; S.init(MP, DM, G, bx);
              Epi4<FMix> E{f}; pg8::gemm_phase<Epi4<FMix>, pg8::StaticOrder, true, true>(lds, g, S, E, tidp); }
            __syncthreads();
            for (int u = vcup; u < 128; u += G) skinny_unit<1>(lds, YN + (size_t)MP * DI, DI, WBR + (size_t)u * 16 * DI, DI, DI, MP, 16 * u, f, wavep, lanep);
            SEAM(P + 4);
        }
        if (IN(P + 5)) {
            const Args& a = fresh_args(); PH_IDS
            const bf16* MIX = WSP(bf16, WS_MIX); const bf16* WOUT = WLP(WL_WOUT);
            RowSrc xsrc; if (l == 0) { xsrc.p = a.in[0]; xsrc.s = a.in[1]; } else { xsrc.p = WSP(float, WS_XF); xsrc.s = WSP(float, WS_XF) + (size_t)MP * DM; }
            const FRes f{xsrc, WSP(float, WS_U)};
            { pg8::Gemm g{MIX, WOUT, MP, DM, DM, DM, DM, 1 << 30, 0}; pg8::StaticOrder S; S.init(MP, DM, G, bx);
              Epi4<FRes> E{f}; pg8::gemm_phase<Epi4<FRes>, pg8::StaticOrder, true, true>(lds, g, S, E, tidp); }
            __syncthreads();
            for (int u = vcup; u < 128; u += G) skinny_unit<1>(lds, MIX + (size_t)MP * DM, DM, WOUT + (size_t)u * 16 * DM, DM, DM, MP, 16 * u, f, wavep, lanep);
            SEAM(P + 5);
        }
        if (IN(P + 6)) { const Args& a = fresh_args(); PH_IDS phase_ln(WSP(float, WS_U), a.in[18] + (size_t)l * DM, a.in[19] + (size_t)l * DM, WSP(float, WS_X1F), WSP(bf16, WS_X1B), gwp, NGW, lanep); SEAM(P + 6); }
        if (IN(P + 7)) {
            const Args& a = fresh_args(); PH_IDS
            const bf16* X1B = WSP(bf16, WS_X1B); const bf16* WUP = WLP(WL_WUP); bf16* HPRE = WSP(bf16, WS_HPRE);
            { pg8::Gemm g{X1B, WUP, MP, 2 * DFF, DM, DM, DM, 1 << 30, 0}; pg8::StaticOrder S; S.init(MP, 2 * DFF, G, bx);
              pg8::EpiBf16<0> E{HPRE, 2 * DFF, nullptr, 0, 0, 1.f};
              pg8::gemm_phase<pg8::EpiBf16<0>, pg8::StaticOrder, true, true>(lds, g, S, E, tidp); }
            __syncthreads();
            const FBf f{HPRE, 2 * DFF};
            for (int u = vcup; u < 172; u += G) skinny_unit<4>(lds, X1B + (size_t)MP * DM, DM, WUP + (size_t)u * 64 * DM, DM, DM, MP, 64 * u, f, wavep, lanep);
            SEAM(P + 7);
        }
        if (IN(P + 8)) { const Args& a = fresh_args(); PH_IDS phase_e2(a, l, vcup, G, tidp); SEAM(P + 8); }
        if (IN(P + 9)) {
            const Args& a = fresh_args(); PH_IDS
            const bf16* HACT = WSP(bf16, WS_HACT); const bf16* WDOWN = WLP(WL_WDOWN);
            RowSrc x1; x1.p = WSP(float, WS_X1F); x1.s = WSP(float, WS_X1F) + (size_t)MP * DM;
            const FRes f{x1, WSP(float, WS_U)};
            { pg8::Gemm g{HACT, WDOWN, MP, DM, DFF, DFF, DFF, 1 << 30, 0}; pg8::StaticOrder S; S.init(MP, DM, G, bx);
              Epi4<FRes> E{f}; pg8::gemm_phase<Epi4<FRes>, pg8::StaticOrder, true, true>(lds, g, S, E, tidp); }
            __syncthreads();
            for (int u = vcup; u < 128; u += G) skinny_unit<1>(lds, HACT + (size_t)MP * DFF, DFF, WDOWN + (size_t)u * 16 * DFF, DFF, DFF, MP, 16 * u, f, wavep, lanep);
            SEAM(P + 9);
        }
        if (IN(P + 10)) {
            const Args& a = fresh_args(); PH_IDS
            if (l == DEPTH - 1) phase_ln(WSP(float, WS_U), a.in[24] + (size_t)l * DM, a.in[25] + (size_t)l * DM, a.out + O_YP, nullptr, gwp, NGW, lanep);
            else phase_ln(WSP(float, WS_U), a.in[24] + (size_t)l * DM, a.in[25] + (size_t)l * DM, WSP(float, WS_XF), WSP(bf16, WS_XB), gwp, NGW, lanep);
            if (l != DEPTH - 1) SEAM(P + 10);
        }
    }
#undef WSP
#undef WLP
#undef IN
#undef SEAM
}

extern "C" void kernel_launch(void* const* d_in, const int* in_sizes, int n_in, void* d_out, int out_size, void* d_ws, size_t ws_size, hipStream_t stream) {
    static int grid = 0;
    if (grid == 0) {
        if (n_in != 26 || (size_t)out_size != O_END || ws_size < WS_END) { fprintf(stderr, "kernel_launch: unexpected n_in %d / out_size %d / ws %zu (want 26 / %zu / >= %zu)\n", n_in, out_size, ws_size, (size_t)O_END, (size_t)WS_END); grid = -1; return; }
        int dev = 0, cus = 0, per_cu = 0;
        if (hipGetDevice(&dev) != hipSuccess || hipDeviceGetAttribute(&cus, hipDeviceAttributeMultiprocessorCount, dev) != hipSuccess) { grid = -1; return; }
        if (hipFuncSetAttribute((const void*)mega_fwd, hipFuncAttributeMaxDynamicSharedMemorySize, LDS_BYTES) != hipSuccess) { fprintf(stderr, "kernel_launch: hipFuncSetAttribute failed\n"); grid = -1; return; }
        if (hipOccupancyMaxActiveBlocksPerMultiprocessor(&per_cu, (const void*)mega_fwd, NWAVES * 64, LDS_BYTES) != hipSuccess || per_cu < 1) { fprintf(stderr, "kernel_launch: occupancy query says %d blocks per CU\n", per_cu); (void)hipGetLastError(); grid = -1; return; }
        grid = cus;
    }
    if (grid < 0) return;
    if (hipMemsetAsync((char*)d_ws + WS_CTL, 0, CTL_ZERO_BYTES, stream) != hipSuccess) return;
    Args a{};
    for (int i = 0; i < 26; ++i) a.in[i] = (const float*)d_in[i];
    a.out = (float*)d_out; a.ws = (unsigned char*)d_ws;
#if MK_PER_PHASE
    for (int p = 0; p < N_PHASES; ++p) { a.ph_lo = p; a.ph_hi = p + 1; hipLaunchKernelGGL(mega_fwd, dim3(grid), dim3(NWAVES * 64), LDS_BYTES, stream, a); }
#else
    a.ph_lo = 0; a.ph_hi = N_PHASES;
    hipLaunchKernelGGL(mega_fwd, dim3(grid), dim3(NWAVES * 64), LDS_BYTES, stream, a);
#endif
}
```

Before: 4.452 ms.

## Split SSD phase: precompute conv, dt cumsum and pooling before the scan

Adds a new phase that runs the depthwise causal conv + SiLU over x/B/C into a dedicated buffer, precomputes softplus(dt), per-chunk cumulative decay and weights, and moves pooling and conv-state outputs into it. The SSD scan unit is restructured to prefetch these precomputed values, use LDS transpose reads, and fuse the decode heads into the same launch when the grid matches. The projection buffer gets a padded leading dimension to avoid channel conflicts, and sigmoid/silu use hardware reciprocal. It also adds REP_MASK repetition scaffolding for timing. The cost is an extra phase barrier and more workspace traffic.

New measurement: 4.073 ms. 1.09x faster.

```diff
diff --git a/kernel.hip b/kernel.hip
--- a/kernel.hip
+++ b/kernel.hip
@@ -185,11 +185,14 @@
 #undef PG8_SCHED
 }
 }
+#ifndef REP_MASK
+#define REP_MASK 0
+#endif
 constexpr int DM = 2048, NB = 4, SEQ = 2048, DEPTH = 2, NDEC = 128;
 constexpr int MP = NB * SEQ;
 constexpr int MT = MP + NDEC;
 constexpr int DI = 4096, NH = 64, HD = 64, NG = 8, DS = 128, CD = 6144;
-constexpr int DP = 2048, PB = 15, DFF = 5504, DIN = 16448, NPROJ = 16384;
+constexpr int DP = 2048, PB = 15, DFF = 5504, DIN = 16448, NPROJ = 16384, LDPJ = NPROJ + 64;
 constexpr int OFF_Z = 0, OFF_XBC = 4096, OFF_DT = 10240, OFF_POOL = 10304, OFF_GATE = 12352;
 constexpr int PC_Z = 0, PC_XBC = 4096, PC_POOL = 10240, PC_GATE = 12288;
 constexpr float ALPHA = 1.4142135623730951f;
@@ -215,7 +218,7 @@
 constexpr size_t WS_XB = WS_W + 2 * WL_SIZE;
 constexpr size_t WS_XF = WS_XB + 33 * MiB;
 constexpr size_t WS_PROJ = WS_XF + 65 * MiB;
-constexpr size_t WS_DT = WS_PROJ + 260 * MiB;
+constexpr size_t WS_DT = WS_PROJ + 262 * MiB;
 constexpr size_t WS_V = WS_DT + 3 * MiB;
 constexpr size_t WS_SSQ = WS_V + 65 * MiB;
 constexpr size_t WS_YN = WS_SSQ + 3 * MiB;
@@ -227,9 +230,14 @@
 constexpr size_t WS_X1B = WS_X1F + 65 * MiB;
 constexpr size_t WS_HPRE = WS_X1B + 33 * MiB;
 constexpr size_t WS_HACT = WS_HPRE + 175 * MiB;
-constexpr size_t WS_END = WS_HACT + 88 * MiB;
+constexpr size_t WS_XC = WS_HACT + 88 * MiB;
+constexpr size_t WS_DTS = WS_XC + 98 * MiB;
+constexpr size_t WS_ACUM = WS_DTS + 3 * MiB;
+constexpr size_t WS_WJ = WS_ACUM + 3 * MiB;
+constexpr size_t WS_END = WS_WJ + 3 * MiB;
+static_assert((size_t)MT * CD * 2 <= 98 * MiB, "act map 3");
 static_assert((size_t)DIN * DM * 2 <= 65 * MiB && (size_t)2 * DFF * DM * 2 <= 43 * MiB && (size_t)DM * DFF * 2 <= 22 * MiB, "weight map");
-static_assert((size_t)MT * NPROJ * 2 <= 260 * MiB && (size_t)MT * DI * 2 <= 65 * MiB && (size_t)MT * DM * 4 <= 65 * MiB && (size_t)MT * DM * 2 <= 33 * MiB, "act map");
+static_assert((size_t)MT * LDPJ * 2 <= 262 * MiB && (size_t)MT * DI * 2 <= 65 * MiB && (size_t)MT * DM * 4 <= 65 * MiB && (size_t)MT * DM * 2 <= 33 * MiB, "act map");
 static_assert((size_t)MT * 2 * DFF * 2 <= 175 * MiB && (size_t)MT * DFF * 2 <= 88 * MiB && (size_t)MT * 64 * 4 <= 3 * MiB, "act map 2");
 constexpr int CW_BAR = 4096;
 
@@ -245,6 +253,7 @@
 typedef short bf16x8 __attribute__((ext_vector_type(8)));
 typedef short bf16x4 __attribute__((ext_vector_type(4)));
 #define LDS_WAIT() asm volatile("s_waitcnt lgkmcnt(0)" ::: "memory")
+#define LDS_BARRIER() do { asm volatile("s_waitcnt lgkmcnt(0)" ::: "memory"); __builtin_amdgcn_s_barrier(); asm volatile("" ::: "memory"); } while (0)
 #define VM_WAIT() asm volatile("s_waitcnt vmcnt(0)" ::: "memory")
 __device__ __forceinline__ unsigned pk2(float lo, float hi) { return pg8::cvt_pk_bf16(lo, hi); }
 __device__ __forceinline__ float bflo(unsigned u) { return __builtin_bit_cast(float, u << 16); }
@@ -252,8 +261,8 @@
 __device__ __forceinline__ float bf1(bf16 u) { return __builtin_bit_cast(float, (unsigned)u << 16); }
 __device__ __forceinline__ f32x4 bf4(v2u u) { return (f32x4){bflo(u.x), bfhi(u.x), bflo(u.y), bfhi(u.y)}; }
 __device__ __forceinline__ v2u pk4(f32x4 v) { v2u r; r.x = pk2(v[0], v[1]); r.y = pk2(v[2], v[3]); return r; }
-__device__ __forceinline__ float siluf(float x) { return x / (1.f + __expf(-x)); }
-__device__ __forceinline__ float sigmf(float x) { return 1.f / (1.f + __expf(-x)); }
+__device__ __forceinline__ float siluf(float x) { return x * __builtin_amdgcn_rcpf(1.f + __expf(-x)); }
+__device__ __forceinline__ float sigmf(float x) { return __builtin_amdgcn_rcpf(1.f + __expf(-x)); }
 __device__ __forceinline__ float softplusf(float x) { return x > 20.f ? x : log1pf(expf(x)); }
 __device__ __forceinline__ float wave_sum(float v) {
 #pragma unroll
@@ -348,15 +357,15 @@
 };
 struct FProj { bf16* PROJ; float* DT;
     __device__ __forceinline__ void operator()(int row, int col, f32x4 v) const {
-        if (col < NPROJ) *(v2u*)(PROJ + (size_t)row * NPROJ + col) = pk4(v);
+        if (col < NPROJ) *(v2u*)(PROJ + (size_t)row * LDPJ + col) = pk4(v);
         else *(f32x4*)(DT + (size_t)row * 64 + (col - NPROJ)) = v; } };
 struct FYb { const float* scale; bf16* YB;
     __device__ __forceinline__ void operator()(int row, int col, f32x4 v) const {
         const f32x4 s = *(const f32x4*)(scale + col); *(v2u*)(YB + (size_t)row * DM + col) = pk4(v * s); } };
 struct FMix { const bf16* PROJ; const float* bg; const bf16* YB; bf16* MIX;
     __device__ __forceinline__ void operator()(int row, int col, f32x4 v) const {
-        const f32x4 ga = bf4(*(const v2u*)(PROJ + (size_t)row * NPROJ + PC_GATE + col)) + *(const f32x4*)(bg + col);
-        const f32x4 gb = bf4(*(const v2u*)(PROJ + (size_t)row * NPROJ + PC_GATE + DM + col)) + *(const f32x4*)(bg + DM + col);
+        const f32x4 ga = bf4(*(const v2u*)(PROJ + (size_t)row * LDPJ + PC_GATE + col)) + *(const f32x4*)(bg + col);
+        const f32x4 gb = bf4(*(const v2u*)(PROJ + (size_t)row * LDPJ + PC_GATE + DM + col)) + *(const f32x4*)(bg + DM + col);
         const f32x4 yb = bf4(*(const v2u*)(YB + (size_t)row * DM + col));
         f32x4 o;
 #pragma unroll
@@ -468,97 +477,210 @@
     }
 }
 
-constexpr int SP = 272;
-constexpr int L_CM = 0, L_BM = 128 * SP, L_BWT = 2 * 128 * SP, L_XT = 3 * 128 * SP, L_SB = L_XT + 64 * SP, L_DTV = L_SB + 64 * SP, L_ACUM = L_DTV + 512, L_SSD_END = L_ACUM + 512;
+__device__ __forceinline__ void ld8bf(const bf16* p, float (&v)[8]) { const v4u w = *(const v4u*)p; v[0] = bflo(w.x); v[1] = bfhi(w.x); v[2] = bflo(w.y); v[3] = bfhi(w.y); v[4] = bflo(w.z); v[5] = bfhi(w.z); v[6] = bflo(w.w); v[7] = bfhi(w.w); }
+__device__ __forceinline__ void ld8f(const float* p, float (&v)[8]) { const f32x4 a0 = *(const f32x4*)p, a1 = *(const f32x4*)(p + 4); v[0] = a0[0]; v[1] = a0[1]; v[2] = a0[2]; v[3] = a0[3]; v[4] = a1[0]; v[5] = a1[1]; v[6] = a1[2]; v[7] = a1[3]; }
+__device__ __forceinline__ void st8f(float* p, const float (&v)[8]) { *(f32x4*)p = (f32x4){v[0], v[1], v[2], v[3]}; *(f32x4*)(p + 4) = (f32x4){v[4], v[5], v[6], v[7]}; }
+__device__ __forceinline__ void phase_a2(const Args& a, int l, int vcu, int G, int tid, int lane, int gw, int NGW, int gt, int NGT) {
+    const bf16* PROJ = (const bf16*)(a.ws + WS_PROJ); bf16* XC = (bf16*)(a.ws + WS_XC);
+    const float* DT = (const float*)(a.ws + WS_DT); float* DTS = (float*)(a.ws + WS_DTS); float* ACUM = (float*)(a.ws + WS_ACUM); float* WJ = (float*)(a.ws + WS_WJ);
+    const float* cw = a.in[8] + (size_t)l * 4 * CD; const float* cb = a.in[9] + (size_t)l * CD;
+    const float* stc = a.in[3] + (size_t)l * NDEC * 3 * CD;
+    for (int r3_ = 0; r3_ < (((REP_MASK >> 15) & 1) ? 2 : 1); ++r3_)
+    for (int ch = tid; ch < CD / 4; ch += 512) {
+        const int c4 = 4 * ch;
+        f32x4 w[4];
+#pragma unroll
+        for (int j = 0; j < 4; ++j) w[j] = *(const f32x4*)(cw + (size_t)j * CD + c4);
+        const f32x4 bias = *(const f32x4*)(cb + c4);
+        for (int r = vcu; r < MP / 32; r += G) {
+            const int row0 = 32 * r, t0 = row0 & (SEQ - 1);
+            v2u raw[35];
+#pragma unroll
+            for (int k = 0; k < 35; ++k) { const int rr = (t0 - 3 + k) >= 0 ? row0 - 3 + k : row0; raw[k] = *(const v2u*)(PROJ + (size_t)rr * LDPJ + PC_XBC + c4); }
+            if (t0 == 0) { raw[0] = (v2u){0u, 0u}; raw[1] = (v2u){0u, 0u}; raw[2] = (v2u){0u, 0u}; }
+#pragma unroll
+            for (int e = 0; e < 32; ++e) { f32x4 y = bias + w[0] * bf4(raw[e]) + w[1] * bf4(raw[e + 1]) + w[2] * bf4(raw[e + 2]) + w[3] * bf4(raw[e + 3]);
+#pragma unroll
+                for (int q = 0; q < 4; ++q) y[q] = siluf(y[q]);
+                *(v2u*)(XC + (size_t)(row0 + e) * CD + c4) = pk4(y); }
+        }
+        for (int s = vcu; s < NDEC; s += G) {
+            f32x4 y = bias;
+#pragma unroll
+            for (int j = 0; j < 3; ++j) y += w[j] * *(const f32x4*)(stc + ((size_t)s * 3 + j) * CD + c4);
+            y += w[3] * bf4(*(const v2u*)(PROJ + (size_t)(MP + s) * LDPJ + PC_XBC + c4));
+#pragma unroll
+            for (int q = 0; q < 4; ++q) y[q] = siluf(y[q]);
+            *(v2u*)(XC + (size_t)(MP + s) * CD + c4) = pk4(y);
+        }
+    }
+    for (int r4_ = 0; r4_ < (((REP_MASK >> 16) & 1) ? 2 : 1); ++r4_) {
+    for (int task = gw; task < NB * (SEQ / 128) * NH; task += NGW) {
+        const int h = task & 63; const size_t row0 = (size_t)(task >> 6) * 128;
+        const float a_h = -expf(a.in[11][l * NH + h]), dtb = a.in[10][l * NH + h];
+        const float d0 = softplusf(DT[(row0 + 2 * lane) * 64 + h] + dtb), d1 = softplusf(DT[(row0 + 2 * lane + 1) * 64 + h] + dtb);
+        const float a0 = d0 * a_h, a1 = d1 * a_h; float s = a0 + a1;
+#pragma unroll
+        for (int o = 1; o < 64; o <<= 1) { const float t = __shfl_up(s, o); if (lane >= o) s += t; }
+        const float aend = __shfl(s, 63), ac0 = s - a1, ac1 = s;
+        DTS[(row0 + 2 * lane) * 64 + h] = d0; DTS[(row0 + 2 * lane + 1) * 64 + h] = d1;
+        ACUM[(row0 + 2 * lane) * 64 + h] = ac0; ACUM[(row0 + 2 * lane + 1) * 64 + h] = ac1;
+        WJ[(row0 + 2 * lane) * 64 + h] = d0 * __expf(aend - ac0); WJ[(row0 + 2 * lane + 1) * 64 + h] = d1 * __expf(aend - ac1);
+    }
+    for (int i = gt; i < NDEC * NH; i += NGT) { const size_t o = (size_t)MP * 64 + i; DTS[o] = softplusf(DT[o] + a.in[10][l * NH + (i & 63)]); }
+    bf16* POOLED = (bf16*)(a.ws + WS_POOLED);
+    const float* stp = a.in[4] + (size_t)l * NDEC * PB * DP;
+    float* op = a.out + O_POOL_P + (size_t)l * NB * PB * DP; float* os = a.out + O_POOL_S + (size_t)l * NDEC * PB * DP;
+    for (int i = gt; i < (MP / 8) * (DP / 8); i += NGT) {
+        const int run = i >> 8, c8 = (i & 255) * 8, win = 2 << (c8 >> 9);
+        const int row0 = 8 * run, t0 = row0 & (SEQ - 1);
+        const bf16* pp = PROJ + (size_t)row0 * LDPJ + PC_POOL + c8;
+        float sum[8], u[8], x[8];
+#pragma unroll
+        for (int e = 0; e < 8; ++e) sum[e] = 0.f;
+#pragma unroll
+        for (int k = 1; k < 16; ++k) { if (k < win) { const bool ok = k <= t0; ld8bf(pp - (size_t)(ok ? k : 0) * LDPJ, x);
+#pragma unroll
+            for (int e = 0; e < 8; ++e) sum[e] += ok ? x[e] : 0.f; } }
+#pragma unroll
+        for (int j = 0; j < 8; ++j) {
+            const int t = t0 + j;
+            ld8bf(pp + (size_t)j * LDPJ, u);
+#pragma unroll
+            for (int e = 0; e < 8; ++e) sum[e] += u[e];
+            const int cnt = (t + 1 < win) ? t + 1 : win; const float inv = 1.f / (float)cnt;
+            v4u o; o.x = pk2(sum[0] * inv - u[0], sum[1] * inv - u[1]); o.y = pk2(sum[2] * inv - u[2], sum[3] * inv - u[3]); o.z = pk2(sum[4] * inv - u[4], sum[5] * inv - u[5]); o.w = pk2(sum[6] * inv - u[6], sum[7] * inv - u[7]);
+            *(v4u*)(POOLED + (size_t)(row0 + j) * DP + c8) = o;
+            if (t >= SEQ - PB) st8f(op + ((size_t)(row0 >> 11) * PB + (t - (SEQ - PB))) * DP + c8, u);
+            const bool ok = (t + 1 - win) >= 0; ld8bf(pp + ((ptrdiff_t)j + 1 - (ok ? win : 0)) * (ptrdiff_t)LDPJ, x);
+#pragma unroll
+            for (int e = 0; e < 8; ++e) sum[e] -= ok ? x[e] : 0.f;
+        }
+    }
+    for (int i = gt; i < NDEC * (DP / 8); i += NGT) {
+        const int s = i >> 8, c8 = (i & 255) * 8, win = 2 << (c8 >> 9), row = MP + s;
+        float u[8], sum[8], x[8]; ld8bf(PROJ + (size_t)row * LDPJ + PC_POOL + c8, u);
+#pragma unroll
+        for (int e = 0; e < 8; ++e) sum[e] = u[e];
+#pragma unroll
+        for (int k = 1; k < 16; ++k) { ld8f(stp + ((size_t)s * PB + (PB - k)) * DP + c8, x); if (k < PB) st8f(os + ((size_t)s * PB + (PB - 1 - k)) * DP + c8, x);
+            if (k < win) {
+#pragma unroll
+                for (int e = 0; e < 8; ++e) sum[e] += x[e]; } }
+        st8f(os + ((size_t)s * PB + PB - 1) * DP + c8, u);
+        const float inv = 1.f / (float)win;
+        v4u o; o.x = pk2(sum[0] * inv - u[0], sum[1] * inv - u[1]); o.y = pk2(sum[2] * inv - u[2], sum[3] * inv - u[3]); o.z = pk2(sum[4] * inv - u[4], sum[5] * inv - u[5]); o.w = pk2(sum[6] * inv - u[6], sum[7] * inv - u[7]);
+        *(v4u*)(POOLED + (size_t)row * DP + c8) = o;
+    }
+    float* ocp = a.out + O_CONV_P + (size_t)l * NB * 3 * CD; float* ocs = a.out + O_CONV_S + (size_t)l * NDEC * 3 * CD;
+    for (int i = gt; i < (NB + NDEC) * 3 * (CD / 8); i += NGT) {
+        const int c8 = (i % (CD / 8)) * 8, j = (i / (CD / 8)) % 3, q = i / (3 * (CD / 8));
+        f32x4 v0, v1; float* o;
+        if (q < NB) { const v4u w = *(const v4u*)(PROJ + (size_t)(q * SEQ + SEQ - 3 + j) * LDPJ + PC_XBC + c8); v0 = (f32x4){bflo(w.x), bfhi(w.x), bflo(w.y), bfhi(w.y)}; v1 = (f32x4){bflo(w.z), bfhi(w.z), bflo(w.w), bfhi(w.w)};
+            o = ocp + ((size_t)q * 3 + j) * CD + c8; }
+        else { const int s = q - NB; o = ocs + ((size_t)s * 3 + j) * CD + c8;
+            if (j < 2) { const float* sp = stc + ((size_t)s * 3 + j + 1) * CD + c8; v0 = *(const f32x4*)sp; v1 = *(const f32x4*)(sp + 4); }
+            else { const v4u w = *(const v4u*)(PROJ + (size_t)(MP + s) * LDPJ + PC_XBC + c8); v0 = (f32x4){bflo(w.x), bfhi(w.x), bflo(w.y), bfhi(w.y)}; v1 = (f32x4){bflo(w.z), bfhi(w.z), bflo(w.w), bfhi(w.w)}; } }
+        *(f32x4*)o = v0; *(f32x4*)(o + 4) = v1;
+    }
+    }
+}
+
+constexpr int SP = 272, SPX = 144;
+constexpr int L_CM = 0, L_BM = 128 * SP, L_XM = 2 * 128 * SP, L_XW = L_XM + 128 * SPX, L_SB = L_XW + 128 * SPX, L_DTV = L_SB + 64 * SP, L_ACUM = L_DTV + 512, L_SSD_END = L_ACUM + 512;
 static_assert(L_SSD_END <= MISC_OFF, "SSD LDS map");
-
-__device__ __forceinline__ void conv_pair_run(const bf16* projseq  , int pcol  , int t0  ,
-                                              const float* cw  , const float* cb, int wcol  , float (&o0)[8], float (&o1)[8]) {
-    float v0[11], v1[11];
-#pragma unroll
-    for (int k = 0; k < 11; ++k) { const int t = t0 - 3 + k; unsigned u = 0u; if (t >= 0) u = *(const unsigned*)(projseq + (size_t)t * NPROJ + pcol); v0[k] = bflo(u); v1[k] = bfhi(u); }
-    float w0[4], w1[4];
-#pragma unroll
-    for (int j = 0; j < 4; ++j) { const float2 w = *(const float2*)(cw + (size_t)j * CD + wcol); w0[j] = w.x; w1[j] = w.y; }
-    const float2 bb = *(const float2*)(cb + wcol);
-#pragma unroll
-    for (int e = 0; e < 8; ++e) {
-        float y0 = bb.x, y1 = bb.y;
-#pragma unroll
-        for (int j = 0; j < 4; ++j) { y0 = fmaf(w0[j], v0[e + j], y0); y1 = fmaf(w1[j], v1[e + j], y1); }
-        o0[e] = siluf(y0); o1[e] = siluf(y1);
-    }
-}
-
-__device__ __forceinline__ void ssd_prompt_unit(const Args& a, LAS unsigned char* lds, int l, int b, int h, int tid, int wave, int lane) {
-    const bf16* PROJ = (const bf16*)(a.ws + WS_PROJ); const float* DT = (const float*)(a.ws + WS_DT);
+typedef short s16x4 __attribute__((ext_vector_type(4)));
+__device__ __forceinline__ bf16x8 tr_pair(LAS unsigned char* p0, LAS unsigned char* p1) {
+    const s16x4 lo = __builtin_amdgcn_ds_read_tr16_b64_v4i16((LAS s16x4*)p0), hi = __builtin_amdgcn_ds_read_tr16_b64_v4i16((LAS s16x4*)p1);
+    return __builtin_shufflevector(lo, hi, 0, 1, 2, 3, 4, 5, 6, 7);
+}
+
+template <bool DEC>
+__device__ __forceinline__ void ssd_prompt_unit(const Args& a, LAS unsigned char* lds, int l, int b, int h, int tid, int wave, int lane, int dq0, int dqs) {
+    const bf16* PROJ = (const bf16*)(a.ws + WS_PROJ); const bf16* XC = (const bf16*)(a.ws + WS_XC);
+    const float* DTS = (const float*)(a.ws + WS_DTS); const float* ACUM = (const float*)(a.ws + WS_ACUM); const float* WJ = (const float*)(a.ws + WS_WJ);
     bf16* V = (bf16*)(a.ws + WS_V); float* SSQ = (float*)(a.ws + WS_SSQ);
-    const float* cw = a.in[8] + (size_t)l * 4 * CD; const float* cb = a.in[9] + (size_t)l * CD;
-    const float a_h = -expf(a.in[11][l * NH + h]), dtb = a.in[10][l * NH + h], Dh = a.in[12][l * NH + h];
-    const int g = h >> 3, l15 = lane & 15, g4 = lane >> 4;
-    const bf16* projseq = PROJ + (size_t)b * SEQ * NPROJ;
+    const float Dh = a.in[12][l * NH + h];
+    const int g = h >> 3, l15 = lane & 15, g4 = lane >> 4, w = wave;
     LAS float* dtv = (LAS float*)(lds + L_DTV); LAS float* acum = (LAS float*)(lds + L_ACUM);
+    v4u pc[4], pb[4], px[2]; float pwj[2], pda = 0.f; v2u pz[4];
+#define SSD_PREFETCH(c_) do { const size_t r0_ = (size_t)b * SEQ + 128 * (c_); \
+        _Pragma("unroll") for (int k = 0; k < 4; ++k) { const int q = tid + 512 * k, row = q >> 4, pcn = q & 15; \
+            pc[k] = *(const v4u*)(XC + (r0_ + row) * CD + DI + NG * DS + g * DS + 8 * pcn); pb[k] = *(const v4u*)(XC + (r0_ + row) * CD + DI + g * DS + 8 * pcn); } \
+        _Pragma("unroll") for (int k = 0; k < 2; ++k) { const int q = tid + 512 * k, row = q >> 3, pcn = q & 7; \
+            px[k] = *(const v4u*)(XC + (r0_ + row) * CD + h * HD + 8 * pcn); pwj[k] = WJ[(r0_ + row) * 64 + h]; } \
+        if (tid < 128) pda = DTS[(r0_ + tid) * 64 + h]; else if (tid < 256) pda = ACUM[(r0_ + tid - 128) * 64 + h]; \
+        } while (0)
+#define SSD_LOADZ(c_) do { const size_t r0_ = (size_t)b * SEQ + 128 * (c_); \
+        _Pragma("unroll") for (int pt = 0; pt < 4; ++pt) pz[pt] = *(const v2u*)(PROJ + (r0_ + 16 * w + l15) * LDPJ + PC_Z + h * HD + 16 * pt + 4 * g4); } while (0)
+    f32x4 ds4[8]; f32x4 dB4 = {0.f, 0.f, 0.f, 0.f}, dC4 = {0.f, 0.f, 0.f, 0.f}; float dxc = 0.f, ddt = 0.f, ddA = 0.f, dz = 0.f, dyv = 0.f, dDh = 0.f;
+    const int n4 = 4 * (lane & 31);
+#define DEC_HDR(k_) do { const int q_ = dq0 + (k_) * dqs, s_ = q_ >> 6, h_ = q_ & 63; const bf16* xrow_ = XC + (size_t)(MP + s_) * CD; \
+        dxc = bf1(xrow_[h_ * HD + lane]); dB4 = bf4(*(const v2u*)(xrow_ + DI + (h_ >> 3) * DS + n4)); dC4 = bf4(*(const v2u*)(xrow_ + DI + NG * DS + (h_ >> 3) * DS + n4)); \
+        ddt = DTS[(size_t)(MP + s_) * 64 + h_]; ddA = __expf(ddt * -expf(a.in[11][l * NH + h_])); dDh = a.in[12][l * NH + h_]; \
+        dz = bf1(PROJ[(size_t)(MP + s_) * LDPJ + PC_Z + h_ * HD + lane]); dyv = 0.f; } while (0)
+#define DEC_LOAD(c_) do { const int q_ = dq0 + ((c_) >> 2) * dqs; const float* sin_ = a.in[2] + ((size_t)l * NDEC * NH + q_) * HD * DS; \
+        _Pragma("unroll") for (int i = 0; i < 8; ++i) ds4[i] = *(const f32x4*)(sin_ + (size_t)(((c_) & 3) * 8 + i + (lane & 32)) * DS + n4); } while (0)
+    if (DEC) { DEC_HDR(0); DEC_LOAD(0); }
+    SSD_PREFETCH(0);
     f32x4 sacc[4];
 #pragma unroll
     for (int pt = 0; pt < 4; ++pt) sacc[pt] = (f32x4){0.f, 0.f, 0.f, 0.f};
     for (int i = tid; i < 64 * SP / 4; i += 512) ((LAS unsigned*)(lds + L_SB))[i] = 0u;
     for (int c = 0; c < SEQ / 128; ++c) {
         const int tc = c * 128;
-        if (wave == 0) {
-            const float d0 = softplusf(DT[(size_t)(b * SEQ + tc + 2 * lane) * 64 + h] + dtb), d1 = softplusf(DT[(size_t)(b * SEQ + tc + 2 * lane + 1) * 64 + h] + dtb);
-            const float a0 = d0 * a_h, a1 = d1 * a_h; float s = a0 + a1;
-#pragma unroll
-            for (int o = 1; o < 64; o <<= 1) { const float t = __shfl_up(s, o); if (lane >= o) s += t; }
-            dtv[2 * lane] = d0; dtv[2 * lane + 1] = d1; acum[2 * lane] = s - a1; acum[2 * lane + 1] = s;
-        }
-        __syncthreads();
-        const float aend = acum[127];
+#pragma unroll
+        for (int k = 0; k < 4; ++k) { const int q = tid + 512 * k, row = q >> 4, pcn = q & 15; *(LAS v4u*)(lds + L_CM + row * SP + 16 * pcn) = pc[k]; *(LAS v4u*)(lds + L_BM + row * SP + 16 * pcn) = pb[k]; }
+#pragma unroll
+        for (int k = 0; k < 2; ++k) { const int q = tid + 512 * k, row = q >> 3, pcn = q & 7; const float wj = pwj[k]; const v4u x = px[k];
+            *(LAS v4u*)(lds + L_XM + row * SPX + 16 * pcn) = x;
+            v4u xw; xw.x = pk2(bflo(x.x) * wj, bfhi(x.x) * wj); xw.y = pk2(bflo(x.y) * wj, bfhi(x.y) * wj); xw.z = pk2(bflo(x.z) * wj, bfhi(x.z) * wj); xw.w = pk2(bflo(x.w) * wj, bfhi(x.w) * wj);
+            *(LAS v4u*)(lds + L_XW + row * SPX + 16 * pcn) = xw; }
+        if (tid < 256) dtv[tid] = pda;
+        if (DEC) {
+            const int q_ = dq0 + (c >> 2) * dqs; float* sout_ = a.out + O_SSM_S + ((size_t)l * NDEC * NH + q_) * HD * DS;
+#pragma unroll
+            for (int i = 0; i < 8; ++i) {
+                const int it = (c & 3) * 8 + i, p = it + (lane & 32);
+                f32x4 S4 = ds4[i];
+                const float xp = __shfl(dxc, p);
+                S4 = S4 * ddA + dB4 * (ddt * xp);
+                float part = (dC4[0] * S4[0] + dC4[1] * S4[1]) + (dC4[2] * S4[2] + dC4[3] * S4[3]);
+                *(f32x4*)(sout_ + (size_t)p * DS + n4) = S4;
+#pragma unroll
+                for (int o = 1; o < 32; o <<= 1) part += __shfl_xor(part, o);
+                if ((lane & 31) == it) dyv = part;
+            }
+            if ((c & 3) == 3) {
+                const int s_ = q_ >> 6, h_ = q_ & 63;
+                const float v = (dyv + dDh * dxc) * siluf(dz);
+                const float ss = wave_sum(v * v);
+                if (lane == 0) SSQ[(size_t)(MP + s_) * 64 + h_] = ss;
+                V[(size_t)(MP + s_) * DI + h_ * HD + lane] = (bf16)(pk2(v, 0.f) & 0xffffu);
+            }
+        }
+        LDS_BARRIER();
+        SSD_LOADZ(c);
+        if (c + 1 < SEQ / 128) { SSD_PREFETCH(c + 1); if (DEC) { if (((c + 1) & 3) == 0) DEC_HDR((c + 1) >> 2); DEC_LOAD(c + 1); } }
         {
-            const int cp = tid & 31, rn = tid >> 5; float o0[8], o1[8];
-            conv_pair_run(projseq, PC_XBC + h * HD + 2 * cp, tc + 8 * rn, cw, cb, h * HD + 2 * cp, o0, o1);
-            v4u w0, w1; w0.x = pk2(o0[0], o0[1]); w0.y = pk2(o0[2], o0[3]); w0.z = pk2(o0[4], o0[5]); w0.w = pk2(o0[6], o0[7]);
-            w1.x = pk2(o1[0], o1[1]); w1.y = pk2(o1[2], o1[3]); w1.z = pk2(o1[4], o1[5]); w1.w = pk2(o1[6], o1[7]);
-            *(LAS v4u*)(lds + L_XT + (2 * cp) * SP + 16 * rn) = w0; *(LAS v4u*)(lds + L_XT + (2 * cp + 1) * SP + 16 * rn) = w1;
-        }
-#pragma unroll
-        for (int k = 0; k < 2; ++k) {
-            const int idx = tid + 512 * k, cp = idx & 63, rn = idx >> 6; float o0[8], o1[8];
-            conv_pair_run(projseq, PC_XBC + DI + g * DS + 2 * cp, tc + 8 * rn, cw, cb, DI + g * DS + 2 * cp, o0, o1);
-            float wj[8];
-#pragma unroll
-            for (int e = 0; e < 8; ++e) { const int j = 8 * rn + e; wj[e] = dtv[j] * __expf(aend - acum[j]); }
-#pragma unroll
-            for (int e = 0; e < 8; ++e) *(LAS unsigned*)(lds + L_BM + (8 * rn + e) * SP + 4 * cp) = pk2(o0[e], o1[e]);
-            v4u w0, w1; w0.x = pk2(o0[0] * wj[0], o0[1] * wj[1]); w0.y = pk2(o0[2] * wj[2], o0[3] * wj[3]); w0.z = pk2(o0[4] * wj[4], o0[5] * wj[5]); w0.w = pk2(o0[6] * wj[6], o0[7] * wj[7]);
-            w1.x = pk2(o1[0] * wj[0], o1[1] * wj[1]); w1.y = pk2(o1[2] * wj[2], o1[3] * wj[3]); w1.z = pk2(o1[4] * wj[4], o1[5] * wj[5]); w1.w = pk2(o1[6] * wj[6], o1[7] * wj[7]);
-            *(LAS v4u*)(lds + L_BWT + (2 * cp) * SP + 16 * rn) = w0; *(LAS v4u*)(lds + L_BWT + (2 * cp + 1) * SP + 16 * rn) = w1;
-        }
-#pragma unroll
-        for (int k = 0; k < 2; ++k) {
-            const int idx = tid + 512 * k, cp = idx & 63, rn = idx >> 6; float o0[8], o1[8];
-            conv_pair_run(projseq, PC_XBC + DI + NG * DS + g * DS + 2 * cp, tc + 8 * rn, cw, cb, DI + NG * DS + g * DS + 2 * cp, o0, o1);
-#pragma unroll
-            for (int e = 0; e < 8; ++e) *(LAS unsigned*)(lds + L_CM + (8 * rn + e) * SP + 4 * cp) = pk2(o0[e], o1[e]);
-        }
-        __syncthreads();
-        {
-            const int w = wave;
             bf16x8 cf[4];
 #pragma unroll
             for (int ks = 0; ks < 4; ++ks) cf[ks] = *(const LAS bf16x8*)(lds + L_CM + (16 * w + l15) * SP + (32 * ks + 8 * g4) * 2);
             const float ai = acum[16 * w + l15];
-            f32x4 gt[8];
+            v2u gp[8];
 #pragma unroll
             for (int jt = 0; jt < 8; ++jt) {
-                gt[jt] = (f32x4){0.f, 0.f, 0.f, 0.f};
+                gp[jt] = (v2u){0u, 0u};
                 if (jt <= w) {
                     f32x4 acc = (f32x4){0.f, 0.f, 0.f, 0.f};
 #pragma unroll
                     for (int ks = 0; ks < 4; ++ks) { const bf16x8 bfr = *(const LAS bf16x8*)(lds + L_BM + (16 * jt + l15) * SP + (32 * ks + 8 * g4) * 2);
                         acc = __builtin_amdgcn_mfma_f32_16x16x32_bf16(bfr, cf[ks], acc, 0, 0, 0); }
                     const f32x4 aj = *(const LAS f32x4*)(acum + 16 * jt + 4 * g4), dj = *(const LAS f32x4*)(dtv + 16 * jt + 4 * g4);
-#pragma unroll
-                    for (int e = 0; e < 4; ++e) { const bool ok = (16 * jt + 4 * g4 + e) <= (16 * w + l15); gt[jt][e] = ok ? acc[e] * __expf(ai - aj[e]) * dj[e] : 0.f; }
+                    f32x4 m4;
+#pragma unroll
+                    for (int e = 0; e < 4; ++e) { const bool ok = (16 * jt + 4 * g4 + e) <= (16 * w + l15); m4[e] = ok ? acc[e] * __expf(ai - aj[e]) * dj[e] : 0.f; }
+                    gp[jt] = pk4(m4);
                 }
             }
             f32x4 ya[4];
@@ -574,12 +696,11 @@
 #pragma unroll
             for (int s = 0; s < 4; ++s) {
                 if (2 * s <= w) {
-                    bf16x8 mf; { const v2u lo = pk4(gt[2 * s]), hi = pk4(gt[2 * s + 1]); v4u m; m.x = lo.x; m.y = lo.y; m.z = hi.x; m.w = hi.y; mf = __builtin_bit_cast(bf16x8, m); }
+                    bf16x8 mf; { const v2u lo = gp[2 * s], hi = gp[2 * s + 1]; v4u m; m.x = lo.x; m.y = lo.y; m.z = hi.x; m.w = hi.y; mf = __builtin_bit_cast(bf16x8, m); }
 #pragma unroll
                     for (int pt = 0; pt < 4; ++pt) {
-                        const v2u lo = *(const LAS v2u*)(lds + L_XT + (16 * pt + l15) * SP + (32 * s + 4 * g4) * 2), hi = *(const LAS v2u*)(lds + L_XT + (16 * pt + l15) * SP + (32 * s + 16 + 4 * g4) * 2);
-                        v4u x; x.x = lo.x; x.y = lo.y; x.z = hi.x; x.w = hi.y;
-                        ya[pt] = __builtin_amdgcn_mfma_f32_16x16x32_bf16(__builtin_bit_cast(bf16x8, x), mf, ya[pt], 0, 0, 0);
+                        LAS unsigned char* xp = lds + L_XM + (32 * s + 4 * g4 + (l15 >> 2)) * SPX + (16 * pt + 4 * (l15 & 3)) * 2;
+                        ya[pt] = __builtin_amdgcn_mfma_f32_16x16x32_bf16(tr_pair(xp, xp + 16 * SPX), mf, ya[pt], 0, 0, 0);
                     }
                 }
             }
@@ -587,64 +708,52 @@
             float ss = 0.f;
 #pragma unroll
             for (int pt = 0; pt < 4; ++pt) {
-                const f32x4 z = bf4(*(const v2u*)(PROJ + r * NPROJ + PC_Z + h * HD + 16 * pt + 4 * g4));
+                const f32x4 z = bf4(pz[pt]);
+                const f32x4 xv = bf4(*(const LAS v2u*)(lds + L_XM + (16 * w + l15) * SPX + (16 * pt + 4 * g4) * 2));
                 f32x4 v;
 #pragma unroll
-                for (int e = 0; e < 4; ++e) { const float xv = bf1(*(const LAS bf16*)(lds + L_XT + (16 * pt + 4 * g4 + e) * SP + (16 * w + l15) * 2));
-                    v[e] = (ya[pt][e] + Dh * xv) * siluf(z[e]); ss += v[e] * v[e]; }
+                for (int e = 0; e < 4; ++e) { v[e] = (ya[pt][e] + Dh * xv[e]) * siluf(z[e]); ss += v[e] * v[e]; }
                 *(v2u*)(V + r * DI + h * HD + 16 * pt + 4 * g4) = pk4(v);
             }
             ss += __shfl_xor(ss, 16); ss += __shfl_xor(ss, 32);
             if (g4 == 0) SSQ[r * 64 + h] = ss;
         }
-        __syncthreads();
+        LDS_BARRIER();
         {
-            const float dec = __expf(aend);
+            const float dec = __expf(acum[127]);
 #pragma unroll
             for (int pt = 0; pt < 4; ++pt) sacc[pt] = sacc[pt] * dec;
 #pragma unroll
             for (int ks = 0; ks < 4; ++ks) {
-                const bf16x8 bw = *(const LAS bf16x8*)(lds + L_BWT + (16 * wave + l15) * SP + (32 * ks + 8 * g4) * 2);
-#pragma unroll
-                for (int pt = 0; pt < 4; ++pt) { const bf16x8 xf = *(const LAS bf16x8*)(lds + L_XT + (16 * pt + l15) * SP + (32 * ks + 8 * g4) * 2);
-                    sacc[pt] = __builtin_amdgcn_mfma_f32_16x16x32_bf16(bw, xf, sacc[pt], 0, 0, 0); }
+                LAS unsigned char* bp = lds + L_BM + (32 * ks + 8 * g4 + (l15 >> 2)) * SP + (16 * w + 4 * (l15 & 3)) * 2;
+                const bf16x8 bw = tr_pair(bp, bp + 4 * SP);
+#pragma unroll
+                for (int pt = 0; pt < 4; ++pt) { LAS unsigned char* xp = lds + L_XW + (32 * ks + 8 * g4 + (l15 >> 2)) * SPX + (16 * pt + 4 * (l15 & 3)) * 2;
+                    sacc[pt] = __builtin_amdgcn_mfma_f32_16x16x32_bf16(bw, tr_pair(xp, xp + 4 * SPX), sacc[pt], 0, 0, 0); }
             }
 #pragma unroll
-            for (int pt = 0; pt < 4; ++pt) *(LAS v2u*)(lds + L_SB + (16 * pt + l15) * SP + (16 * wave + 4 * g4) * 2) = pk4(sacc[pt]);
-        }
-        __syncthreads();
-    }
+            for (int pt = 0; pt < 4; ++pt) *(LAS v2u*)(lds + L_SB + (16 * pt + l15) * SP + (16 * w + 4 * g4) * 2) = pk4(sacc[pt]);
+        }
+        LDS_BARRIER();
+    }
+#undef SSD_PREFETCH
+#undef SSD_LOADZ
+#undef DEC_HDR
+#undef DEC_LOAD
     float* so = a.out + O_SSM_P + (((size_t)l * NB + b) * NH + h) * HD * DS;
 #pragma unroll
-    for (int pt = 0; pt < 4; ++pt) *(f32x4*)(so + (size_t)(16 * pt + l15) * DS + 16 * wave + 4 * g4) = sacc[pt];
-}
-
-__device__ __forceinline__ f32x4 conv_vec4_dec(const float* stc  , const bf16* prow  , const float* cw, const float* cb, int ch) {
-    f32x4 y = *(const f32x4*)(cb + ch);
-#pragma unroll
-    for (int j = 0; j < 3; ++j) y += *(const f32x4*)(cw + (size_t)j * CD + ch) * *(const f32x4*)(stc + (size_t)j * CD + ch);
-    y += *(const f32x4*)(cw + (size_t)3 * CD + ch) * bf4(*(const v2u*)(prow + PC_XBC + ch));
-    f32x4 o;
-#pragma unroll
-    for (int e = 0; e < 4; ++e) o[e] = siluf(y[e]);
-    return o;
-}
+    for (int pt = 0; pt < 4; ++pt) *(f32x4*)(so + (size_t)(16 * pt + l15) * DS + 16 * w + 4 * g4) = sacc[pt];
+}
+
 __device__ __forceinline__ void ssd_decode_pair(const Args& a, int l, int s, int h, int lane) {
-    const bf16* PROJ = (const bf16*)(a.ws + WS_PROJ); const float* DT = (const float*)(a.ws + WS_DT);
+    const bf16* PROJ = (const bf16*)(a.ws + WS_PROJ); const bf16* XC = (const bf16*)(a.ws + WS_XC); const float* DTS = (const float*)(a.ws + WS_DTS);
     bf16* V = (bf16*)(a.ws + WS_V); float* SSQ = (float*)(a.ws + WS_SSQ);
-    const float* cw = a.in[8] + (size_t)l * 4 * CD; const float* cb = a.in[9] + (size_t)l * CD;
-    const float a_h = -expf(a.in[11][l * NH + h]), dtb = a.in[10][l * NH + h], Dh = a.in[12][l * NH + h];
+    const float a_h = -expf(a.in[11][l * NH + h]), Dh = a.in[12][l * NH + h];
     const int g = h >> 3, r = MP + s, n4 = 4 * (lane & 31);
-    const float* stc = a.in[3] + ((size_t)l * NDEC + s) * 3 * CD;
-    const bf16* prow = PROJ + (size_t)r * NPROJ;
-    float xc;
-    { const int ch = h * HD + lane; float y = cb[ch];
-#pragma unroll
-      for (int j = 0; j < 3; ++j) y = fmaf(cw[(size_t)j * CD + ch], stc[(size_t)j * CD + ch], y);
-      y = fmaf(cw[(size_t)3 * CD + ch], bf1(prow[PC_XBC + ch]), y); xc = siluf(y); }
-    const f32x4 B4 = conv_vec4_dec(stc, prow, cw, cb, DI + g * DS + n4);
-    const f32x4 C4 = conv_vec4_dec(stc, prow, cw, cb, DI + NG * DS + g * DS + n4);
-    const float dt = softplusf(DT[(size_t)r * 64 + h] + dtb), dA = __expf(dt * a_h);
+    const bf16* xrow = XC + (size_t)r * CD;
+    const float xc = bf1(xrow[h * HD + lane]);
+    const f32x4 B4 = bf4(*(const v2u*)(xrow + DI + g * DS + n4)), C4 = bf4(*(const v2u*)(xrow + DI + NG * DS + g * DS + n4));
+    const float dt = DTS[(size_t)r * 64 + h], dA = __expf(dt * a_h);
     const float* sin = a.in[2] + (((size_t)l * NDEC + s) * NH + h) * HD * DS;
     float* sout = a.out + O_SSM_S + (((size_t)l * NDEC + s) * NH + h) * HD * DS;
     float yv = 0.f;
@@ -660,7 +769,7 @@
         for (int o = 1; o < 32; o <<= 1) part += __shfl_xor(part, o);
         if ((lane & 31) == it) yv = part;
     }
-    const float z = bf1(prow[PC_Z + h * HD + lane]);
+    const float z = bf1(PROJ[(size_t)r * LDPJ + PC_Z + h * HD + lane]);
     const float v = (yv + Dh * xc) * siluf(z);
     const float ss = wave_sum(v * v);
     if (lane == 0) SSQ[(size_t)r * 64 + h] = ss;
@@ -668,8 +777,7 @@
 }
 
 __device__ __forceinline__ void phase_b2(const Args& a, int l, int gt, int NGT) {
-    const bf16* PROJ = (const bf16*)(a.ws + WS_PROJ); const bf16* V = (const bf16*)(a.ws + WS_V); const float* SSQ = (const float*)(a.ws + WS_SSQ);
-    bf16* YN = (bf16*)(a.ws + WS_YN); bf16* POOLED = (bf16*)(a.ws + WS_POOLED);
+    const bf16* V = (const bf16*)(a.ws + WS_V); const float* SSQ = (const float*)(a.ws + WS_SSQ); bf16* YN = (bf16*)(a.ws + WS_YN);
     for (int i = gt; i < MT * (DI / 8); i += NGT) {
         const int row = i >> 9, c8 = (i & 511) * 8, grp = c8 >> 9;
         const f32x4 q0 = *(const f32x4*)(SSQ + (size_t)row * 64 + grp * 8), q1 = *(const f32x4*)(SSQ + (size_t)row * 64 + grp * 8 + 4);
@@ -678,44 +786,6 @@
         v4u o; o.x = pk2(bflo(u.x) * rstd, bfhi(u.x) * rstd); o.y = pk2(bflo(u.y) * rstd, bfhi(u.y) * rstd); o.z = pk2(bflo(u.z) * rstd, bfhi(u.z) * rstd); o.w = pk2(bflo(u.w) * rstd, bfhi(u.w) * rstd);
         *(v4u*)(YN + (size_t)row * DI + c8) = o;
     }
-    const float* stp = a.in[4] + (size_t)l * NDEC * PB * DP;
-    float* op = a.out + O_POOL_P + (size_t)l * NB * PB * DP; float* os = a.out + O_POOL_S + (size_t)l * NDEC * PB * DP;
-    for (int i = gt; i < MT * (DP / 8); i += NGT) {
-        const int row = i >> 8, c8 = (i & 255) * 8, win = 2 << (c8 >> 9);
-        const v4u uu = *(const v4u*)(PROJ + (size_t)row * NPROJ + PC_POOL + c8);
-        float u[8] = {bflo(uu.x), bfhi(uu.x), bflo(uu.y), bfhi(uu.y), bflo(uu.z), bfhi(uu.z), bflo(uu.w), bfhi(uu.w)};
-        float sum[8];
-#pragma unroll
-        for (int e = 0; e < 8; ++e) sum[e] = u[e];
-        int cnt;
-        if (row < MP) {
-            const int t = row & (SEQ - 1); cnt = (t + 1 < win) ? t + 1 : win;
-            for (int k = 1; k < cnt; ++k) { const v4u w = *(const v4u*)(PROJ + (size_t)(row - k) * NPROJ + PC_POOL + c8);
-                sum[0] += bflo(w.x); sum[1] += bfhi(w.x); sum[2] += bflo(w.y); sum[3] += bfhi(w.y); sum[4] += bflo(w.z); sum[5] += bfhi(w.z); sum[6] += bflo(w.w); sum[7] += bfhi(w.w); }
-            if (t >= SEQ - PB) { float* o = op + ((size_t)(row >> 11) * PB + (t - (SEQ - PB))) * DP + c8; *(f32x4*)o = (f32x4){u[0], u[1], u[2], u[3]}; *(f32x4*)(o + 4) = (f32x4){u[4], u[5], u[6], u[7]}; }
-        } else {
-            const int s = row - MP; cnt = win;
-            for (int k = 1; k < win; ++k) { const float* sp = stp + ((size_t)s * PB + (PB - k)) * DP + c8; const f32x4 w0 = *(const f32x4*)sp, w1 = *(const f32x4*)(sp + 4);
-                sum[0] += w0[0]; sum[1] += w0[1]; sum[2] += w0[2]; sum[3] += w0[3]; sum[4] += w1[0]; sum[5] += w1[1]; sum[6] += w1[2]; sum[7] += w1[3]; }
-            for (int j = 0; j < PB - 1; ++j) { const float* sp = stp + ((size_t)s * PB + j + 1) * DP + c8; float* o = os + ((size_t)s * PB + j) * DP + c8; *(f32x4*)o = *(const f32x4*)sp; *(f32x4*)(o + 4) = *(const f32x4*)(sp + 4); }
-            float* o = os + ((size_t)s * PB + PB - 1) * DP + c8; *(f32x4*)o = (f32x4){u[0], u[1], u[2], u[3]}; *(f32x4*)(o + 4) = (f32x4){u[4], u[5], u[6], u[7]};
-        }
-        const float inv = 1.f / (float)cnt;
-        v4u o; o.x = pk2(sum[0] * inv - u[0], sum[1] * inv - u[1]); o.y = pk2(sum[2] * inv - u[2], sum[3] * inv - u[3]); o.z = pk2(sum[4] * inv - u[4], sum[5] * inv - u[5]); o.w = pk2(sum[6] * inv - u[6], sum[7] * inv - u[7]);
-        *(v4u*)(POOLED + (size_t)row * DP + c8) = o;
-    }
-    const float* stc = a.in[3] + (size_t)l * NDEC * 3 * CD;
-    float* ocp = a.out + O_CONV_P + (size_t)l * NB * 3 * CD; float* ocs = a.out + O_CONV_S + (size_t)l * NDEC * 3 * CD;
-    for (int i = gt; i < (NB + NDEC) * 3 * (CD / 8); i += NGT) {
-        const int c8 = (i % (CD / 8)) * 8, j = (i / (CD / 8)) % 3, q = i / (3 * (CD / 8));
-        f32x4 v0, v1; float* o;
-        if (q < NB) { const v4u w = *(const v4u*)(PROJ + (size_t)(q * SEQ + SEQ - 3 + j) * NPROJ + PC_XBC + c8); v0 = (f32x4){bflo(w.x), bfhi(w.x), bflo(w.y), bfhi(w.y)}; v1 = (f32x4){bflo(w.z), bfhi(w.z), bflo(w.w), bfhi(w.w)};
-            o = ocp + ((size_t)q * 3 + j) * CD + c8; }
-        else { const int s = q - NB; o = ocs + ((size_t)s * 3 + j) * CD + c8;
-            if (j < 2) { const float* sp = stc + ((size_t)s * 3 + j + 1) * CD + c8; v0 = *(const f32x4*)sp; v1 = *(const f32x4*)(sp + 4); }
-            else { const v4u w = *(const v4u*)(PROJ + (size_t)(MP + s) * NPROJ + PC_XBC + c8); v0 = (f32x4){bflo(w.x), bfhi(w.x), bflo(w.y), bfhi(w.y)}; v1 = (f32x4){bflo(w.z), bfhi(w.z), bflo(w.w), bfhi(w.w)}; } }
-        *(f32x4*)o = v0; *(f32x4*)(o + 4) = v1;
-    }
 }
 
 __device__ __forceinline__ void phase_ln(const float* U, const float* g, const float* b, float* outf, bf16* outb, int gw, int NGW, int lane) {
@@ -745,9 +815,6 @@
     const f32x4 b0 = *(const f32x4*)(fb + col), b1 = *(const f32x4*)(fb + col + 4);
     bias[0] = b0[0]; bias[1] = b0[1]; bias[2] = b0[2]; bias[3] = b0[3]; bias[4] = b1[0]; bias[5] = b1[1]; bias[6] = b1[2]; bias[7] = b1[3];
 }
-__device__ __forceinline__ void ld8bf(const bf16* p, float (&v)[8]) { const v4u w = *(const v4u*)p; v[0] = bflo(w.x); v[1] = bfhi(w.x); v[2] = bflo(w.y); v[3] = bfhi(w.y); v[4] = bflo(w.z); v[5] = bfhi(w.z); v[6] = bflo(w.w); v[7] = bfhi(w.w); }
-__device__ __forceinline__ void ld8f(const float* p, float (&v)[8]) { const f32x4 a0 = *(const f32x4*)p, a1 = *(const f32x4*)(p + 4); v[0] = a0[0]; v[1] = a0[1]; v[2] = a0[2]; v[3] = a0[3]; v[4] = a1[0]; v[5] = a1[1]; v[6] = a1[2]; v[7] = a1[3]; }
-__device__ __forceinline__ void st8f(float* p, const float (&v)[8]) { *(f32x4*)p = (f32x4){v[0], v[1], v[2], v[3]}; *(f32x4*)(p + 4) = (f32x4){v[4], v[5], v[6], v[7]}; }
 __device__ __forceinline__ void phase_e2(const Args& a, int l, int vcu, int G, int tid) {
     const bf16* HPRE = (const bf16*)(a.ws + WS_HPRE); bf16* HACT = (bf16*)(a.ws + WS_HACT);
     const float* fw = a.in[21] + (size_t)l * 3 * 2 * DFF; const float* fb = a.in[22] + (size_t)l * 2 * DFF;
@@ -764,18 +831,25 @@
         for (int e = 0; e < 8; ++e) { g2[e] = 0.f; g1[e] = 0.f; v2[e] = 0.f; v1[e] = 0.f; }
         if (t0 >= 2) { ld8bf(HPRE + (size_t)(r0 - 2) * 2 * DFF + c8, g2); ld8bf(HPRE + (size_t)(r0 - 2) * 2 * DFF + DFF + c8, v2);
                        ld8bf(HPRE + (size_t)(r0 - 1) * 2 * DFF + c8, g1); ld8bf(HPRE + (size_t)(r0 - 1) * 2 * DFF + DFF + c8, v1); }
-        for (int i = 0; i < 32; ++i) {
-            const int r = r0 + i, t = t0 + i;
-            float g0[8], v0[8]; ld8bf(HPRE + (size_t)r * 2 * DFF + c8, g0); ld8bf(HPRE + (size_t)r * 2 * DFF + DFF + c8, v0);
-            float o[8];
-#pragma unroll
-            for (int e = 0; e < 8; ++e) { const float hg = bg_[e] + wg[0][e] * g2[e] + wg[1][e] * g1[e] + wg[2][e] * g0[e], hv = bv[e] + wv[0][e] * v2[e] + wv[1][e] * v1[e] + wv[2][e] * v0[e]; o[e] = siluf(hg) * hv; }
-            v4u w; w.x = pk2(o[0], o[1]); w.y = pk2(o[2], o[3]); w.z = pk2(o[4], o[5]); w.w = pk2(o[6], o[7]);
-            *(v4u*)(HACT + (size_t)r * DFF + c8) = w;
-            if (t >= SEQ - 2) { float* o2 = ofp + ((size_t)(r >> 11) * 2 + (t - (SEQ - 2))) * 2 * DFF; st8f(o2 + c8, g0); st8f(o2 + DFF + c8, v0); }
-#pragma unroll
-            for (int e = 0; e < 8; ++e) { g2[e] = g1[e]; g1[e] = g0[e]; v2[e] = v1[e]; v1[e] = v0[e]; }
-        }
+        for (int i4 = 0; i4 < 32; i4 += 4) {
+            v4u gq[4], vq[4];
+#pragma unroll
+            for (int q = 0; q < 4; ++q) { gq[q] = *(const v4u*)(HPRE + (size_t)(r0 + i4 + q) * 2 * DFF + c8); vq[q] = *(const v4u*)(HPRE + (size_t)(r0 + i4 + q) * 2 * DFF + DFF + c8); }
+#pragma unroll
+            for (int q = 0; q < 4; ++q) {
+                const int r = r0 + i4 + q;
+                const float g0[8] = {bflo(gq[q].x), bfhi(gq[q].x), bflo(gq[q].y), bfhi(gq[q].y), bflo(gq[q].z), bfhi(gq[q].z), bflo(gq[q].w), bfhi(gq[q].w)};
+                const float v0[8] = {bflo(vq[q].x), bfhi(vq[q].x), bflo(vq[q].y), bfhi(vq[q].y), bflo(vq[q].z), bfhi(vq[q].z), bflo(vq[q].w), bfhi(vq[q].w)};
+                float o[8];
+#pragma unroll
+                for (int e = 0; e < 8; ++e) { const float hg = bg_[e] + wg[0][e] * g2[e] + wg[1][e] * g1[e] + wg[2][e] * g0[e], hv = bv[e] + wv[0][e] * v2[e] + wv[1][e] * v1[e] + wv[2][e] * v0[e]; o[e] = siluf(hg) * hv; }
+                v4u w; w.x = pk2(o[0], o[1]); w.y = pk2(o[2], o[3]); w.z = pk2(o[4], o[5]); w.w = pk2(o[6], o[7]);
+                *(v4u*)(HACT + (size_t)r * DFF + c8) = w;
+#pragma unroll
+                for (int e = 0; e < 8; ++e) { g2[e] = g1[e]; g1[e] = g0[e]; v2[e] = v1[e]; v1[e] = v0[e]; }
+            }
+        }
+        if (t0 + 32 == SEQ) { float* o2 = ofp + (size_t)(r0 >> 11) * 2 * 2 * DFF; st8f(o2 + c8, g2); st8f(o2 + DFF + c8, v2); st8f(o2 + 2 * DFF + c8, g1); st8f(o2 + 2 * DFF + DFF + c8, v1); }
         }
         for (int s = vcu; s < NDEC; s += G) {
             const int r = MP + s;
@@ -793,7 +867,7 @@
     }
 }
 
-constexpr int PH_PER_LAYER = 11, N_PHASES = 1 + DEPTH * PH_PER_LAYER;
+constexpr int PH_PER_LAYER = 12, N_PHASES = 1 + DEPTH * PH_PER_LAYER;
 #ifndef MK_PER_PHASE
 #define MK_PER_PHASE 0
 #endif
@@ -812,38 +886,48 @@
     if (!MK_PER_PHASE) bar = xcd_barrier_post(ctl + CW_BAR, MISC + 8);
     const int lo = args.ph_lo, hi = args.ph_hi;
 #define IN(k) (lo <= (k) && (k) < hi)
+#define REPS(k) for (int rep_ = 0; rep_ < (((REP_MASK >> (k)) & 1) ? 2 : 1); ++rep_)
+#define REP_BAR(k) do { if (((REP_MASK >> (k)) & 1) && rep_ == 0 && !MK_PER_PHASE) xcd_barrier(bar); } while (0)
 #define SEAM(k) do { if (!MK_PER_PHASE && IN((k) + 1)) xcd_barrier(bar); } while (0)
 
 #define PH_IDS int tidp = tid; asm volatile("" : "+v"(tidp)); int vcup = vcu; asm volatile("" : "+s"(vcup)); const int lanep = tidp & 63, wavep = __builtin_amdgcn_readfirstlane(tidp >> 6); \
     const int gwp = vcup * NWAVES + wavep, gtp = vcup * 512 + tidp; (void)lanep; (void)wavep; (void)gwp; (void)gtp;
-    if (IN(0)) { const Args& a = fresh_args(); PH_IDS p0_prologue(a, lds, gwp, NGW, gtp, NGT, wavep, lanep); SEAM(0); }
+    if (IN(0)) { REPS(12) { const Args& a = fresh_args(); PH_IDS p0_prologue(a, lds, gwp, NGW, gtp, NGT, wavep, lanep); REP_BAR(12); } SEAM(0); }
 
 #define WSP(T, off) ((T*)(a.ws + (off)))
 #define WLP(off) ((const bf16*)(a.ws + WS_W + (size_t)l * WL_SIZE + (off)))
     for (int l = 0; l < DEPTH; ++l) {
         const int P = 1 + l * PH_PER_LAYER;
-        if (IN(P + 0)) {
+        if (IN(P + 0)) { REPS(0) {
             const Args& a = fresh_args(); PH_IDS
             bf16* XB = WSP(bf16, WS_XB); bf16* PROJ = WSP(bf16, WS_PROJ); const bf16* WIN = WLP(WL_WIN);
             { pg8::Gemm g{XB, WIN, MP, NPROJ, DM, DM, DM, 1 << 30, 0}; pg8::StaticOrder S; S.init(MP, NPROJ, G, bx);
-              pg8::EpiBf16<0> E{PROJ, NPROJ, nullptr, 0, 0, 1.f};
+              pg8::EpiBf16<0> E{PROJ, LDPJ, nullptr, 0, 0, 1.f};
               pg8::gemm_phase<pg8::EpiBf16<0>, pg8::StaticOrder, true, true>(lds, g, S, E, tidp); }
             __syncthreads();
             const FProj f{PROJ, WSP(float, WS_DT)};
+            for (int r5_ = 0; r5_ < (((REP_MASK >> 19) & 1) ? 2 : 1); ++r5_)
             for (int u = vcup; u < 257 + 64; u += G) {
                 if (u < 257) skinny_unit<4>(lds, XB + (size_t)MP * DM, DM, WIN + (size_t)u * 64 * DM, DM, DM, MP, 64 * u, f, wavep, lanep);
                 else skinny_unit<4>(lds, XB + (size_t)(u - 257) * 128 * DM, DM, WIN + (size_t)NPROJ * DM, DM, DM, (u - 257) * 128, NPROJ, f, wavep, lanep);
             }
+            REP_BAR(0); }
             SEAM(P + 0);
         }
-        if (IN(P + 1)) {
+        if (IN(P + 1)) { REPS(1) { const Args& a = fresh_args(); PH_IDS phase_a2(a, l, vcup, G, tidp, lanep, gwp, NGW, gtp, NGT); REP_BAR(1); } SEAM(P + 1); }
+        if (IN(P + 2)) { REPS(2) {
             const Args& a = fresh_args(); PH_IDS
-            for (int u = vcup; u < NB * NH; u += G) ssd_prompt_unit(a, lds, l, u / NH, u % NH, tidp, wavep, lanep);
-            for (int q = gwp; q < NDEC * NH; q += NGW) ssd_decode_pair(a, l, q / NH, q % NH, lanep);
-            SEAM(P + 1);
-        }
-        if (IN(P + 2)) { const Args& a = fresh_args(); PH_IDS phase_b2(a, l, gtp, NGT); SEAM(P + 2); }
-        if (IN(P + 3)) {
+            if (G * 4 * NWAVES == NDEC * NH && G == NB * NH) {
+                ssd_prompt_unit<true>(a, lds, l, vcup / NH, vcup % NH, tidp, wavep, lanep, gwp, NGW);
+            } else {
+                for (int u = vcup; u < NB * NH; u += G) ssd_prompt_unit<false>(a, lds, l, u / NH, u % NH, tidp, wavep, lanep, 0, 0);
+                for (int q = gwp; q < NDEC * NH; q += NGW) ssd_decode_pair(a, l, q / NH, q % NH, lanep);
+            }
+            REP_BAR(2); }
+            SEAM(P + 2);
+        }
+        if (IN(P + 3)) { REPS(3) { const Args& a = fresh_args(); PH_IDS phase_b2(a, l, gtp, NGT); REP_BAR(3); } SEAM(P + 3); }
+        if (IN(P + 4)) { REPS(4) {
             const Args& a = fresh_args(); PH_IDS
             const bf16* POOLED = WSP(bf16, WS_POOLED); const bf16* WPOOL = WLP(WL_WPOOL);
             const FYb f{a.in[16] + (size_t)l * DP, WSP(bf16, WS_YB)};
@@ -851,19 +935,22 @@
               Epi4<FYb> E{f}; pg8::gemm_phase<Epi4<FYb>, pg8::StaticOrder, true, true>(lds, g, S, E, tidp); }
             __syncthreads();
             for (int u = vcup; u < 128; u += G) skinny_unit<1>(lds, POOLED + (size_t)MP * DP + (u / 32) * 512, DP, WPOOL + (size_t)u * 16 * 512, 512, 512, MP, 16 * u, f, wavep, lanep);
-            SEAM(P + 3);
-        }
-        if (IN(P + 4)) {
+            REP_BAR(4); }
+            SEAM(P + 4);
+        }
+        if (IN(P + 5)) { REPS(5) {
             const Args& a = fresh_args(); PH_IDS
             const bf16* YN = WSP(bf16, WS_YN); const bf16* WBR = WLP(WL_WBR);
             const FMix f{WSP(bf16, WS_PROJ), a.in[7] + (size_t)l * 2 * DM, WSP(bf16, WS_YB), WSP(bf16, WS_MIX)};
             { pg8::Gemm g{YN, WBR, MP, DM, DI, DI, DI, 1 << 30, 0}; pg8::StaticOrder S; S.init(MP, DM, G, bx);
               Epi4<FMix> E{f}; pg8::gemm_phase<Epi4<FMix>, pg8::StaticOrder, true, true>(lds, g, S, E, tidp); }
             __syncthreads();
+            for (int r5_ = 0; r5_ < (((REP_MASK >> 17) & 1) ? 2 : 1); ++r5_)
             for (int u = vcup; u < 128; u += G) skinny_unit<1>(lds, YN + (size_t)MP * DI, DI, WBR + (size_t)u * 16 * DI, DI, DI, MP, 16 * u, f, wavep, lanep);
-            SEAM(P + 4);
-        }
-        if (IN(P + 5)) {
+            REP_BAR(5); }
+            SEAM(P + 5);
+        }
+        if (IN(P + 6)) { REPS(6) {
             const Args& a = fresh_args(); PH_IDS
             const bf16* MIX = WSP(bf16, WS_MIX); const bf16* WOUT = WLP(WL_WOUT);
             RowSrc xsrc; if (l == 0) { xsrc.p = a.in[0]; xsrc.s = a.in[1]; } else { xsrc.p = WSP(float, WS_XF); xsrc.s = WSP(float, WS_XF) + (size_t)MP * DM; }
@@ -872,10 +959,11 @@
               Epi4<FRes> E{f}; pg8::gemm_phase<Epi4<FRes>, pg8::StaticOrder, true, true>(lds, g, S, E, tidp); }
             __syncthreads();
             for (int u = vcup; u < 128; u += G) skinny_unit<1>(lds, MIX + (size_t)MP * DM, DM, WOUT + (size_t)u * 16 * DM, DM, DM, MP, 16 * u, f, wavep, lanep);
-            SEAM(P + 5);
-        }
-        if (IN(P + 6)) { const Args& a = fresh_args(); PH_IDS phase_ln(WSP(float, WS_U), a.in[18] + (size_t)l * DM, a.in[19] + (size_t)l * DM, WSP(float, WS_X1F), WSP(bf16, WS_X1B), gwp, NGW, lanep); SEAM(P + 6); }
-        if (IN(P + 7)) {
+            REP_BAR(6); }
+            SEAM(P + 6);
+        }
+        if (IN(P + 7)) { REPS(7) { const Args& a = fresh_args(); PH_IDS phase_ln(WSP(float, WS_U), a.in[18] + (size_t)l * DM, a.in[19] + (size_t)l * DM, WSP(float, WS_X1F), WSP(bf16, WS_X1B), gwp, NGW, lanep); REP_BAR(7); } SEAM(P + 7); }
+        if (IN(P + 8)) { REPS(8) {
             const Args& a = fresh_args(); PH_IDS
             const bf16* X1B = WSP(bf16, WS_X1B); const bf16* WUP = WLP(WL_WUP); bf16* HPRE = WSP(bf16, WS_HPRE);
             { pg8::Gemm g{X1B, WUP, MP, 2 * DFF, DM, DM, DM, 1 << 30, 0}; pg8::StaticOrder S; S.init(MP, 2 * DFF, G, bx);
@@ -884,10 +972,11 @@
             __syncthreads();
             const FBf f{HPRE, 2 * DFF};
             for (int u = vcup; u < 172; u += G) skinny_unit<4>(lds, X1B + (size_t)MP * DM, DM, WUP + (size_t)u * 64 * DM, DM, DM, MP, 64 * u, f, wavep, lanep);
-            SEAM(P + 7);
-        }
-        if (IN(P + 8)) { const Args& a = fresh_args(); PH_IDS phase_e2(a, l, vcup, G, tidp); SEAM(P + 8); }
-        if (IN(P + 9)) {
+            REP_BAR(8); }
+            SEAM(P + 8);
+        }
+        if (IN(P + 9)) { REPS(9) { const Args& a = fresh_args(); PH_IDS phase_e2(a, l, vcup, G, tidp); REP_BAR(9); } SEAM(P + 9); }
+        if (IN(P + 10)) { REPS(10) {
             const Args& a = fresh_args(); PH_IDS
             const bf16* HACT = WSP(bf16, WS_HACT); const bf16* WDOWN = WLP(WL_WDOWN);
             RowSrc x1; x1.p = WSP(float, WS_X1F); x1.s = WSP(float, WS_X1F) + (size_t)MP * DM;
@@ -895,14 +984,17 @@
             { pg8::Gemm g{HACT, WDOWN, MP, DM, DFF, DFF, DFF, 1 << 30, 0}; pg8::StaticOrder S; S.init(MP, DM, G, bx);
               Epi4<FRes> E{f}; pg8::gemm_phase<Epi4<FRes>, pg8::StaticOrder, true, true>(lds, g, S, E, tidp); }
             __syncthreads();
+            for (int r5_ = 0; r5_ < (((REP_MASK >> 18) & 1) ? 2 : 1); ++r5_)
             for (int u = vcup; u < 128; u += G) skinny_unit<1>(lds, HACT + (size_t)MP * DFF, DFF, WDOWN + (size_t)u * 16 * DFF, DFF, DFF, MP, 16 * u, f, wavep, lanep);
-            SEAM(P + 9);
-        }
-        if (IN(P + 10)) {
+            REP_BAR(10); }
+            SEAM(P + 10);
+        }
+        if (IN(P + 11)) { REPS(11) {
             const Args& a = fresh_args(); PH_IDS
             if (l == DEPTH - 1) phase_ln(WSP(float, WS_U), a.in[24] + (size_t)l * DM, a.in[25] + (size_t)l * DM, a.out + O_YP, nullptr, gwp, NGW, lanep);
             else phase_ln(WSP(float, WS_U), a.in[24] + (size_t)l * DM, a.in[25] + (size_t)l * DM, WSP(float, WS_XF), WSP(bf16, WS_XB), gwp, NGW, lanep);
-            if (l != DEPTH - 1) SEAM(P + 10);
+            REP_BAR(11); }
+            if (l != DEPTH - 1) SEAM(P + 11);
         }
     }
 #undef WSP
```
